# Kernel optimization log

Hardware: AMD Instinct MI355X
Metric: run time of the kernel (lower is better)

## Reference

```python
"""Two layers of a bidirectional hybrid encoder trunk with parallel head groups.

Each layer: pre-RMSNorm -> one combined input projection whose columns are
partitioned between (A) a Fourier token-mixing group (4 channel groups of 64)
and (B) a multi-head latent attention group (6 heads, low-rank q / kv latents,
decoupled shared rotary key, per-head QK RMSNorm, non-causal softmax over all
positions). Each group's output gets a branch RMSNorm, the two are concatenated
(256 + 768 = 1024) and mapped by one output projection into the residual.
Then pre-RMSNorm -> squared-ReLU MLP (hidden 4 * D_MODEL) -> residual.

Inputs: x (BATCH, SEQ, D_MODEL) float32, positions (BATCH, SEQ) int32,
per-layer parameters stacked on a leading DEPTH axis.
Output: (BATCH, SEQ, D_MODEL).
"""
import math
import jax, jax.numpy as jnp
from jax import lax

D_MODEL = 1024
BATCH = 16
SEQ = 2048
DEPTH = 2

F_GROUPS = 4
F_GROUP_DIM = 64
F_WIDTH = F_GROUPS * F_GROUP_DIM
N_HEADS = 6
Q_LORA = 256
KV_LORA = 256
QK_NOPE = 128
QK_ROPE = 64
V_DIM = 128
QK_DIM = QK_NOPE + QK_ROPE
A_WIDTH = N_HEADS * V_DIM
MIX_WIDTH = F_WIDTH + A_WIDTH
IN_WIDTH = F_WIDTH + Q_LORA + KV_LORA + QK_ROPE
ROPE_BASE = 10000.0
Q_BLOCK = 128
MAX_POS_OFFSET = 1024
D_FF = 4 * D_MODEL
EPS = 1e-6


def rms_norm(x, g):
    xf = x.astype(jnp.float32)
    y = xf * lax.rsqrt(jnp.mean(xf * xf, axis=-1, keepdims=True) + EPS)
    return (y * g.astype(jnp.float32)).astype(x.dtype)


def rotary_tables(positions):
    half = QK_ROPE // 2
    inv_freq = ROPE_BASE ** (-jnp.arange(half, dtype=jnp.float32) / half)
    ang = positions.astype(jnp.float32)[..., None] * inv_freq
    return jnp.cos(ang)[:, :, None, :], jnp.sin(ang)[:, :, None, :]


def apply_rotary(x, cos, sin):
    xf = x.astype(jnp.float32)
    x1, x2 = jnp.split(xf, 2, axis=-1)
    out = jnp.concatenate([x1 * cos - x2 * sin, x2 * cos + x1 * sin], axis=-1)
    return out.astype(x.dtype)


def fourier_mixer(u, w_fourier):
    b, s, _ = u.shape
    ug = u.reshape(b, s, F_GROUPS, F_GROUP_DIM).astype(jnp.float32)
    fr = jnp.real(jnp.fft.fft2(ug, axes=(1, 3), norm='ortho'))
    y = jnp.einsum('bsgc,gcd->bsgd', fr, w_fourier.astype(jnp.float32))
    return y.reshape(b, s, F_WIDTH).astype(u.dtype)


def dense_attention(q, k, v):
    b, s, h, dk = q.shape
    dv = v.shape[-1]
    nblk = s // Q_BLOCK
    scale = 1.0 / math.sqrt(dk)
    kf = jnp.transpose(k, (0, 2, 1, 3)).astype(jnp.float32)
    vf = jnp.transpose(v, (0, 2, 1, 3)).astype(jnp.float32)
    qb = jnp.transpose(q, (0, 2, 1, 3)).reshape(b, h, nblk, Q_BLOCK, dk)
    qb = jnp.transpose(qb, (2, 0, 1, 3, 4))

    def one_block(qblk):
        scores = jnp.einsum('bhqd,bhkd->bhqk', qblk.astype(jnp.float32), kf) * scale
        probs = jax.nn.softmax(scores, axis=-1)
        return jnp.einsum('bhqk,bhkd->bhqd', probs, vf)

    o = lax.map(one_block, qb)
    o = jnp.transpose(o, (1, 0, 3, 2, 4)).reshape(b, s, h, dv)
    return o.astype(q.dtype)


def mla_mixer(c_q, c_kv, k_pe, cos, sin, q_a_g, w_q_up, kv_a_g, w_kv_up, q_norm_g, k_norm_g):
    b, s, _ = c_q.shape
    q = (rms_norm(c_q, q_a_g) @ w_q_up).reshape(b, s, N_HEADS, QK_DIM)
    kv = (rms_norm(c_kv, kv_a_g) @ w_kv_up).reshape(b, s, N_HEADS, QK_NOPE + V_DIM)
    k_nope, v = kv[..., :QK_NOPE], kv[..., QK_NOPE:]
    k_pe_h = jnp.broadcast_to(k_pe[:, :, None, :], (b, s, N_HEADS, QK_ROPE))
    k = jnp.concatenate([k_nope, k_pe_h], axis=-1)
    q = rms_norm(q, q_norm_g)
    k = rms_norm(k, k_norm_g)
    q = jnp.concatenate([q[..., :QK_NOPE], apply_rotary(q[..., QK_NOPE:], cos, sin)], axis=-1)
    k = jnp.concatenate([k[..., :QK_NOPE], apply_rotary(k[..., QK_NOPE:], cos, sin)], axis=-1)
    o = dense_attention(q, k, v)
    return o.reshape(b, s, A_WIDTH)


def setup_inputs(seed: int = 0) -> dict:
    key = jax.random.key(seed)
    ks = jax.random.split(key, 18)
    f32 = jnp.float32

    def w(k, shape, fan_in):
        return jax.random.normal(k, shape, f32) * (fan_in ** -0.5)

    def gain(k, shape):
        return 1.0 + 0.05 * jax.random.normal(k, shape, f32)

    x = jax.random.normal(ks[0], (BATCH, SEQ, D_MODEL), f32)
    offsets = jax.random.randint(ks[1], (BATCH, 1), 0, MAX_POS_OFFSET, dtype=jnp.int32)
    positions = (jnp.arange(SEQ, dtype=jnp.int32)[None, :] + offsets).astype(jnp.int32)
    return {
        'x': x,
        'positions': positions,
        'attn_norm_g': gain(ks[2], (DEPTH, D_MODEL)),
        'w_in': w(ks[3], (DEPTH, D_MODEL, IN_WIDTH), D_MODEL),
        'w_fourier': w(ks[4], (DEPTH, F_GROUPS, F_GROUP_DIM, F_GROUP_DIM), F_GROUP_DIM),
        'q_a_g': gain(ks[5], (DEPTH, Q_LORA)),
        'w_q_up': w(ks[6], (DEPTH, Q_LORA, N_HEADS * QK_DIM), Q_LORA),
        'kv_a_g': gain(ks[7], (DEPTH, KV_LORA)),
        'w_kv_up': w(ks[8], (DEPTH, KV_LORA, N_HEADS * (QK_NOPE + V_DIM)), KV_LORA),
        'q_norm_g': gain(ks[9], (DEPTH, QK_DIM)),
        'k_norm_g': gain(ks[10], (DEPTH, QK_DIM)),
        'fourier_out_g': gain(ks[11], (DEPTH, F_WIDTH)),
        'attn_out_g': gain(ks[12], (DEPTH, A_WIDTH)),
        'w_out': w(ks[13], (DEPTH, MIX_WIDTH, D_MODEL), MIX_WIDTH),
        'mlp_norm_g': gain(ks[14], (DEPTH, D_MODEL)),
        'w_mlp_in': w(ks[15], (DEPTH, D_MODEL, D_FF), D_MODEL),
        'w_mlp_out': w(ks[16], (DEPTH, D_FF, D_MODEL), D_FF),
    }


def reference(x, positions, attn_norm_g, w_in, w_fourier, q_a_g, w_q_up, kv_a_g, w_kv_up,
              q_norm_g, k_norm_g, fourier_out_g, attn_out_g, w_out, mlp_norm_g,
              w_mlp_in, w_mlp_out):
    cos, sin = rotary_tables(positions)
    splits = [F_WIDTH, F_WIDTH + Q_LORA, F_WIDTH + Q_LORA + KV_LORA]
    for l in range(DEPTH):
        h = rms_norm(x, attn_norm_g[l])
        z = h @ w_in[l]
        z_f, c_q, c_kv, k_pe = jnp.split(z, splits, axis=-1)
        y_f = rms_norm(fourier_mixer(z_f, w_fourier[l]), fourier_out_g[l])
        y_a = rms_norm(mla_mixer(c_q, c_kv, k_pe, cos, sin, q_a_g[l], w_q_up[l], kv_a_g[l],
                                 w_kv_up[l], q_norm_g[l], k_norm_g[l]), attn_out_g[l])
        x = x + jnp.concatenate([y_f, y_a], axis=-1) @ w_out[l]
        hm = rms_norm(x, mlp_norm_g[l]) @ w_mlp_in[l]
        x = x + jnp.square(jax.nn.relu(hm)) @ w_mlp_out[l]
    return x
```

## Files before the change

kernel.hip:

```cpp
#include <hip/hip_runtime.h>
#include <cstdio>
#include <cstdint>

typedef unsigned short bf16_t;
typedef short bf16x8 __attribute__((ext_vector_type(8)));
typedef float f32x4 __attribute__((ext_vector_type(4)));
typedef unsigned u32x4 __attribute__((ext_vector_type(4)));
typedef unsigned u32x2 __attribute__((ext_vector_type(2)));
#define LAS __attribute__((address_space(3)))

constexpr int BATCH = 16, SEQ = 2048, DM = 1024, T = BATCH * SEQ, DEPTH = 2;
constexpr int FW = 256, QL = 256, KVL = 256, ROPE_D = 64, NOPE = 128, VD = 128, NH = 6, QKD = 192;
constexpr int INW = 832, INWP = 1024, QUPW = NH * QKD  , QUPWP = 1280, KVUPW = NH * 256  , AW = NH * VD  , FF = 4096;
constexpr float EPS = 1e-6f;
constexpr float QSCALE = 0.07216878364870322f * 1.4426950408889634f;
constexpr float DFT_NRM = 0.0027621358640099515f;

constexpr size_t MiB = 1u << 20;
constexpr size_t WS_CTL = 0;
constexpr size_t WS_W = 1 * MiB, LW = 22 * MiB;
constexpr size_t OW_IN = 0, OW_QUP = 2 * MiB, OW_KVUP = OW_QUP + 640 * 1024, OW_OUT = OW_KVUP + 768 * 1024, OW_MI = OW_OUT + 2 * MiB, OW_MO = OW_MI + 8 * MiB, OW_Y = OW_MO + 8 * MiB;
static_assert(OW_Y + 256 * 1024 <= LW, "layer weight block");
constexpr size_t WS_F = 45 * MiB;
constexpr size_t WS_SSQX = 61 * MiB;
constexpr size_t WS_SSQCQ = 63 * MiB, WS_SSQCKV = WS_SSQCQ + 512 * 1024;
constexpr size_t WS_XB = 64 * MiB;
constexpr size_t WS_MIX = 128 * MiB;
constexpr size_t WS_Q = 192 * MiB;
constexpr size_t WS_K = 264 * MiB;
constexpr size_t WS_V = 336 * MiB;
constexpr size_t WS_PQ = 384 * MiB;
constexpr size_t WS_UT = 416 * MiB;
constexpr size_t WS_H = 192 * MiB;
constexpr size_t WS_CQ = 448 * MiB, WS_CKV = 464 * MiB;
constexpr size_t WS_KPE = 480 * MiB;
constexpr size_t WS_ROPE = 484 * MiB;
constexpr size_t WS_SSQPE = 492 * MiB;
constexpr size_t WS_SSQA = WS_SSQPE + 256 * 1024;
constexpr size_t WS_RSTD = 494 * MiB;
constexpr size_t WS_END = 495 * MiB;
constexpr size_t WS_KRAW = 384 * MiB;
constexpr size_t WS_S = 384 * MiB;

__device__ __forceinline__ unsigned f2bf(float f) { unsigned u = __builtin_bit_cast(unsigned, f); return (u + 0x7fffu + ((u >> 16) & 1u)) >> 16; }
__device__ __forceinline__ unsigned pk2(float lo, float hi) { return f2bf(lo) | (f2bf(hi) << 16); }
__device__ __forceinline__ float bf2f(bf16_t h) { return __builtin_bit_cast(float, (unsigned)h << 16); }
__device__ __forceinline__ float add_xor32(float v) { auto rr = __builtin_amdgcn_permlane32_swap(__float_as_uint(v), __float_as_uint(v), false, false); return __uint_as_float(rr[0]) + __uint_as_float(rr[1]); }
__device__ __forceinline__ float add_xor16(float v) { return v + __uint_as_float(__builtin_amdgcn_ds_swizzle(__float_as_uint(v), 0x401F)); }
__device__ __forceinline__ float add_xor1(float v) { return v + __uint_as_float(__builtin_amdgcn_ds_swizzle(__float_as_uint(v), 0x041F)); }
__device__ __forceinline__ float wave_sum(float v) {
#pragma unroll
    for (int o = 1; o < 64; o <<= 1) v += __shfl_xor(v, o);
    return v;
}

struct Params {
    const float* x; const int* pos; const float* in[15];
    float* out; unsigned char* ws; int ph_lo, ph_hi, sub, pad;
};
enum { I_ANG = 0, I_WIN, I_WF, I_QAG, I_WQUP, I_KVAG, I_WKVUP, I_QNG, I_KNG, I_FOG, I_AOG, I_WOUT, I_MNG, I_WMI, I_WMO };

namespace pg8 {
#define PG8_LAS __attribute__((address_space(3)))
typedef unsigned short bf16_t;
typedef short bf16x8 __attribute__((ext_vector_type(8)));
typedef float f32x4 __attribute__((ext_vector_type(4)));
typedef unsigned u32x4 __attribute__((ext_vector_type(4)));
constexpr int BM = 256, BK = 64, HALF = 128, HTB = HALF * BK * 2  , STAGE_BYTES = 8 * HTB, NXCD = 8, WGM = 8;

__host__ __device__ __forceinline__ int lds_byte(int r, int c) { const int st = (r >> 4) * 2 + (c >> 5), rr = r & 15, cc = c & 31, ob = rr * 64 + cc * 2; return st * 1024 + (ob ^ (((ob >> 9) & 1) << 5)); }
__host__ __device__ __forceinline__ void stage_rc(int b, int& R, int& C) { const int st = b / 1024, sb = b % 1024, swz = sb ^ (((sb >> 9) & 1) << 5); R = (st >> 1) * 16 + swz / 64; C = (st & 1) * 32 + (swz % 64) / 2; }
__host__ __device__ __forceinline__ int perm32(int rho) { const int n = rho >> 4, i = rho & 15; return 8 * (i >> 2) + 4 * n + (i & 3); }

struct Unit { int pm, pn; };
struct Gemm { const bf16_t* A; const bf16_t* Bt; int M, N, K; };

struct StaticOrder {
    int nM, nN, nwg, G, c;
    __host__ __device__ void init(int M, int N, int G_, int c_) { nM = M / BM; nN = N / BM; nwg = nM * nN; G = G_; c = c_; }
    __host__ __device__ bool next(int i, Unit& u) const {
        const long L = (long)i * G + c; if (L >= nwg) return false;
        int wgid = (int)L; { const int q = nwg / NXCD, r = nwg % NXCD, xcd = wgid % NXCD, off = wgid / NXCD; wgid = (xcd < r ? xcd * (q + 1) : r * (q + 1) + (xcd - r) * q) + off; }
        const int nig = WGM * nN, gid = wgid / nig, fm = gid * WGM, gsz = (nM - fm) < WGM ? (nM - fm) : WGM;
        u.pm = fm + ((wgid % nig) % gsz); u.pn = (wgid % nig) / gsz; return true;
    }
    __device__ __forceinline__ void a_ready(const Unit&) const {}
    __device__ __forceinline__ void done(const Unit&) const {}
};

template <class Epi, class Sched, bool ALIGN_EPI = false, bool SP2 = false>
__device__ __forceinline__ void gemm_phase(PG8_LAS unsigned char* lds, const Gemm g, const Sched& S, const Epi& E, const int tid) {
    const int wid = __builtin_amdgcn_readfirstlane(tid >> 6), lane = tid & 63, wr = wid >> 2, wc = wid & 3, fr = lane & 15, fq = lane >> 4;
    int K_ = g.K; asm volatile("" : "+s"(K_));
    const int K = K_, nt = K / BK;
    unsigned voffA[2], voffB[2];
#pragma unroll
    for (int i = 0; i < 2; ++i) { int R, C; stage_rc(tid * 16 + i * 8192, R, C); const int Rb = Epi::PERM ? ((R & ~31) + perm32(R & 31)) : R;
        voffA[i] = (unsigned)(R * K + C) * 2u; voffB[i] = (unsigned)(Rb * K + C) * 2u; }
    const size_t kstep = (size_t)(BK * 2);
    const size_t hstep = (size_t)HALF * K * 2;
    const size_t tstep = 2 * hstep;
    const unsigned ldsw = (unsigned)wid * 1024u;
    const int aoff = lds_byte(wr * 64 + fr, fq * 8), boff = lds_byte(wc * 32 + fr, fq * 8);
#define PG8_SA(b, h) (((b) * 2 + (h)) * HTB)
#define PG8_SB(b, h) ((4 + (b) * 2 + (h)) * HTB)
#define PG8_STAGE(bufoff, gbase, voff) do { _Pragma("unroll") for (int _i = 0; _i < 2; ++_i) \
        __builtin_amdgcn_global_load_lds((const unsigned*)((const char*)(gbase) + (voff)[_i]), (PG8_LAS unsigned*)(lds + (bufoff) + ldsw + _i * 8192), 16, 0, 0); } while (0)
#define PG8_LDA(dst, b, h) do { _Pragma("unroll") for (int m = 0; m < 4; ++m) _Pragma("unroll") for (int k = 0; k < 2; ++k) dst[m][k] = *(const PG8_LAS bf16x8*)(lds + PG8_SA(b, h) + aoff + m * 2048 + k * 1024); } while (0)
#define PG8_LDB(dst, b, h) do { _Pragma("unroll") for (int n = 0; n < 2; ++n) _Pragma("unroll") for (int k = 0; k < 2; ++k) dst[n][k] = *(const PG8_LAS bf16x8*)(lds + PG8_SB(b, h) + boff + n * 2048 + k * 1024); } while (0)
#define PG8_MMA(ai, bj, At, Bt) do { __builtin_amdgcn_s_setprio(1); _Pragma("unroll") for (int m = 0; m < 4; ++m) _Pragma("unroll") for (int n = 0; n < 2; ++n) _Pragma("unroll") for (int k = 0; k < 2; ++k) \
        acc[ai][bj][m][n] = __builtin_amdgcn_mfma_f32_16x16x32_bf16(Bt[n][k], At[m][k], acc[ai][bj][m][n], 0, 0, 0); __builtin_amdgcn_s_setprio(0); } while (0)
#define PG8_WAIT_V(n) asm volatile("s_waitcnt vmcnt(" #n ")" ::: "memory")
#define PG8_WAIT_L(n) asm volatile("s_waitcnt lgkmcnt(" #n ")" ::: "memory")
#define PG8_BAR __builtin_amdgcn_s_barrier()
#define PG8_SCHED __builtin_amdgcn_sched_barrier(0)
    Unit cur, nxt; int ui = 0;
    if (!S.next(0, cur)) return;
    f32x4 acc[2][2][4][2];
#pragma unroll
    for (int a = 0; a < 2; ++a)
#pragma unroll
        for (int b = 0; b < 2; ++b)
#pragma unroll
            for (int m = 0; m < 4; ++m)
#pragma unroll
                for (int n = 0; n < 2; ++n) acc[a][b][m][n] = (f32x4){0.f, 0.f, 0.f, 0.f};
    bf16x8 At[4][2], B0[2][2], B1[2][2];
    const char* cA = (const char*)g.A + (size_t)cur.pm * tstep; const char* cB = (const char*)g.Bt + (size_t)cur.pn * tstep;
    S.a_ready(cur);
    if constexpr (SP2) {
        PG8_STAGE(PG8_SB(0, 0), cB, voffB); PG8_STAGE(PG8_SB(0, 1), cB + hstep, voffB); PG8_STAGE(PG8_SA(0, 0), cA, voffA); PG8_STAGE(PG8_SA(0, 1), cA + hstep, voffA);
        if (wr == 1) PG8_BAR;
        PG8_WAIT_V(2); PG8_BAR;
        PG8_STAGE(PG8_SB(1, 0), cB + kstep, voffB); PG8_STAGE(PG8_SA(1, 0), cA + kstep, voffA); PG8_STAGE(PG8_SB(1, 1), cB + hstep + kstep, voffB);
        PG8_WAIT_V(6); PG8_BAR;
    } else {
        PG8_STAGE(PG8_SB(0, 0), cB, voffB); PG8_STAGE(PG8_SA(0, 0), cA, voffA); PG8_STAGE(PG8_SB(0, 1), cB + hstep, voffB); PG8_STAGE(PG8_SA(0, 1), cA + hstep, voffA);
        if (wr == 1) PG8_BAR;
        PG8_WAIT_V(4); PG8_BAR;
        PG8_STAGE(PG8_SB(1, 0), cB + kstep, voffB); PG8_STAGE(PG8_SA(1, 0), cA + kstep, voffA); PG8_STAGE(PG8_SB(1, 1), cB + hstep + kstep, voffB);
        PG8_WAIT_V(6); PG8_BAR;
    }
    for (;;) {
        const bool has_next = S.next(ui + 1, nxt);
        const char* nA = has_next ? (const char*)g.A + (size_t)nxt.pm * tstep : cA; const char* nB = has_next ? (const char*)g.Bt + (size_t)nxt.pn * tstep : cB;
        for (int t = 0; t < nt; t += 2) {
            const bool last = (t == nt - 2);
            const char* a1 = cA + (size_t)(t + 1) * kstep;
            const char* a2 = last ? nA : cA + (size_t)(t + 2) * kstep; const char* b2 = last ? nB : cB + (size_t)(t + 2) * kstep;
            const char* a3 = a2 + kstep; const char* b3 = b2 + kstep;
            if (last && has_next) S.a_ready(nxt);
            if constexpr (SP2) {
            PG8_LDB(B0, 0, 0); PG8_LDB(B1, 0, 1); PG8_SCHED; PG8_LDA(At, 0, 0); PG8_STAGE(PG8_SA(1, 1), a1 + hstep, voffA);
            PG8_WAIT_V(8); PG8_WAIT_L(0); PG8_BAR; PG8_MMA(0, 0, At, B0); PG8_MMA(0, 1, At, B1); PG8_BAR; PG8_SCHED;
            PG8_LDA(At, 0, 1); PG8_STAGE(PG8_SB(0, 0), b2, voffB); PG8_STAGE(PG8_SB(0, 1), b2 + hstep, voffB); PG8_STAGE(PG8_SA(0, 0), a2, voffA);
            PG8_WAIT_V(8); PG8_WAIT_L(0); PG8_BAR; PG8_MMA(1, 0, At, B0); PG8_MMA(1, 1, At, B1); PG8_BAR; PG8_SCHED;
            PG8_LDB(B0, 1, 0); PG8_LDB(B1, 1, 1); PG8_SCHED; PG8_LDA(At, 1, 0); PG8_STAGE(PG8_SA(0, 1), a2 + hstep, voffA);
            PG8_WAIT_V(8); PG8_WAIT_L(0); PG8_BAR; PG8_MMA(0, 0, At, B0); PG8_MMA(0, 1, At, B1); PG8_BAR; PG8_SCHED;
            PG8_LDA(At, 1, 1); PG8_STAGE(PG8_SB(1, 0), b3, voffB); PG8_STAGE(PG8_SB(1, 1), b3 + hstep, voffB); PG8_STAGE(PG8_SA(1, 0), a3, voffA);
            PG8_WAIT_V(8); PG8_WAIT_L(0); PG8_BAR; PG8_MMA(1, 0, At, B0); PG8_MMA(1, 1, At, B1); PG8_BAR; PG8_SCHED;
            } else {
            PG8_LDB(B0, 0, 0); PG8_SCHED; PG8_LDA(At, 0, 0); PG8_STAGE(PG8_SA(1, 1), a1 + hstep, voffA);
            PG8_WAIT_L(8); PG8_BAR; PG8_WAIT_L(0); PG8_MMA(0, 0, At, B0); PG8_BAR; PG8_SCHED;
            PG8_LDB(B1, 0, 1); PG8_STAGE(PG8_SB(0, 0), b2, voffB);
            PG8_BAR; PG8_WAIT_L(0); PG8_MMA(0, 1, At, B1); PG8_BAR;
            PG8_LDA(At, 0, 1); PG8_STAGE(PG8_SA(0, 0), a2, voffA);
            PG8_BAR; PG8_WAIT_L(0); PG8_MMA(1, 0, At, B0); PG8_BAR; PG8_SCHED;
            PG8_STAGE(PG8_SB(0, 1), b2 + hstep, voffB);
            PG8_WAIT_V(6); PG8_BAR; PG8_MMA(1, 1, At, B1); PG8_BAR;
            PG8_LDB(B0, 1, 0); PG8_SCHED; PG8_LDA(At, 1, 0); PG8_STAGE(PG8_SA(0, 1), a2 + hstep, voffA);
            PG8_WAIT_L(8); PG8_BAR; PG8_WAIT_L(0); PG8_MMA(0, 0, At, B0); PG8_BAR; PG8_SCHED;
            PG8_LDB(B1, 1, 1); PG8_STAGE(PG8_SB(1, 0), b3, voffB);
            PG8_BAR; PG8_WAIT_L(0); PG8_MMA(0, 1, At, B1); PG8_BAR;
            PG8_LDA(At, 1, 1); PG8_STAGE(PG8_SA(1, 0), a3, voffA);
            PG8_BAR; PG8_WAIT_L(0); PG8_MMA(1, 0, At, B0); PG8_BAR; PG8_SCHED;
            PG8_STAGE(PG8_SB(1, 1), b3 + hstep, voffB);
            PG8_WAIT_V(6); PG8_BAR; PG8_MMA(1, 1, At, B1); PG8_BAR;
            }
            if constexpr (Epi::MIDK > 0) { if (t + 2 == Epi::MIDK) E.midk(acc, cur, wr, fr); }
        }
        if constexpr (ALIGN_EPI) { if (wr == 0) PG8_BAR; }
        if constexpr (!Epi::AFTER_DRAIN) { E(acc, cur, wr, wc, fr, fq); S.done(cur); }
        if (!has_next) break;
#pragma unroll
        for (int a = 0; a < 2; ++a)
#pragma unroll
            for (int b = 0; b < 2; ++b)
#pragma unroll
                for (int m = 0; m < 4; ++m)
#pragma unroll
                    for (int n = 0; n < 2; ++n) acc[a][b][m][n] = (f32x4){0.f, 0.f, 0.f, 0.f};
        cur = nxt; cA = nA; cB = nB; ++ui;
        if constexpr (ALIGN_EPI) { if (wr == 1) PG8_BAR; }
    }
    PG8_WAIT_V(0);
    if constexpr (!ALIGN_EPI) { if (wr == 0) PG8_BAR; }
    PG8_BAR;
    if constexpr (Epi::AFTER_DRAIN) { E.fused(acc, cur, wr, wc, fr, fq, lds, wid, lane); S.done(cur); }
#undef PG8_SA
#undef PG8_SB
#undef PG8_STAGE
#undef PG8_LDA
#undef PG8_LDB
#undef PG8_MMA
#undef PG8_WAIT_V
#undef PG8_WAIT_L
#undef PG8_BAR
#undef PG8_SCHED
}
}

namespace pg8 {
__device__ __forceinline__ unsigned cvt_pk_bf16(float lo, float hi) { unsigned r; asm volatile("v_cvt_pk_bf16_f32 %0, %1, %2" : "=v"(r) : "v"(lo), "v"(hi)); return r; }
__device__ __forceinline__ u32x4 pack8(const f32x4 a, const f32x4 b) { u32x4 w; w.x = cvt_pk_bf16(a[0], a[1]); w.y = cvt_pk_bf16(a[2], a[3]); w.z = cvt_pk_bf16(b[0], b[1]); w.w = cvt_pk_bf16(b[2], b[3]); return w; }
__device__ __forceinline__ float sum4(const f32x4 a) { return (a[0] + a[1]) + (a[2] + a[3]); }
__device__ __forceinline__ float ssq4(const f32x4 a) { return (a[0] * a[0] + a[1] * a[1]) + (a[2] * a[2] + a[3] * a[3]); }
__device__ __forceinline__ float rstd16(const float* p, float invn) { const f32x4* q = (const f32x4*)p; const f32x4 a = q[0], b = q[1], c = q[2], d = q[3]; return rsqrtf(((sum4(a) + sum4(b)) + (sum4(c) + sum4(d))) * invn + 1e-6f); }
__device__ __forceinline__ float rstd4(const float* p, float invn) { const f32x4 a = *(const f32x4*)p; return rsqrtf(sum4(a) * invn + 1e-6f); }
__device__ __forceinline__ float fq_sum(float s) { return add_xor32(add_xor16(s)); }

struct EpiMlpIn { static constexpr bool PERM = true, AFTER_DRAIN = false; static constexpr int MIDK = 0;
    const float* ssqx; bf16_t* H;
    __device__ __forceinline__ void operator()(const f32x4 (&acc)[2][2][4][2], const Unit& u, int wr, int wc, int fr, int fq) const {
        const int row0 = u.pm * BM + wr * 64 + fr, col0 = u.pn * BM + wc * 32 + 8 * fq;
#pragma unroll
        for (int ai = 0; ai < 2; ++ai)
#pragma unroll
            for (int m = 0; m < 4; ++m) { const int row = row0 + ai * HALF + m * 16; const float rs = rstd16(ssqx + (size_t)row * 16, 1.f / 1024.f);
                bf16_t* rowp = H + (size_t)row * 4096 + col0;
#pragma unroll
                for (int bj = 0; bj < 2; ++bj) { f32x4 v0 = acc[ai][bj][m][0] * rs, v1 = acc[ai][bj][m][1] * rs;
#pragma unroll
                    for (int i = 0; i < 4; ++i) { const float a = fmaxf(v0[i], 0.f), b = fmaxf(v1[i], 0.f); v0[i] = a * a; v1[i] = b * b; }
                    *(u32x4*)(rowp + bj * HALF) = pack8(v0, v1); } asm volatile("" ::: "memory"); }
    }
};
template <int MIDK_> struct EpiRes { static constexpr bool PERM = true, AFTER_DRAIN = false; static constexpr int MIDK = MIDK_;
    const float* xold; float* xnew; bf16_t* XB; float* ssqx; const float* ssqa;
    __device__ __forceinline__ void midk(f32x4 (&acc)[2][2][4][2], const Unit& u, int wr, int fr) const {
#pragma unroll
        for (int ai = 0; ai < 2; ++ai)
#pragma unroll
            for (int m = 0; m < 4; ++m) { const int row = u.pm * BM + ai * HALF + wr * 64 + m * 16 + fr; const f32x4 a = *(const f32x4*)(ssqa + (size_t)row * 8), b = *(const f32x4*)(ssqa + (size_t)row * 8 + 4);
                const float rs = rsqrtf((sum4(a) + (b[0] + b[1])) * (1.f / 768.f) + 1e-6f);
#pragma unroll
                for (int bj = 0; bj < 2; ++bj)
#pragma unroll
                    for (int n = 0; n < 2; ++n) acc[ai][bj][m][n] *= rs; asm volatile("" ::: "memory"); }
    }
    __device__ __forceinline__ void operator()(const f32x4 (&acc)[2][2][4][2], const Unit& u, int wr, int wc, int fr, int fq) const {
        const int row0 = u.pm * BM + wr * 64 + fr, col0 = u.pn * BM + wc * 32 + 8 * fq;
#pragma unroll
        for (int ai = 0; ai < 2; ++ai)
#pragma unroll
            for (int m = 0; m < 4; ++m) { const int row = row0 + ai * HALF + m * 16; float s = 0.f;
#pragma unroll
                for (int bj = 0; bj < 2; ++bj) { const size_t off = (size_t)row * 1024 + col0 + bj * HALF;
                    const f32x4 o0 = *(const f32x4*)(xold + off) + acc[ai][bj][m][0], o1 = *(const f32x4*)(xold + off + 4) + acc[ai][bj][m][1];
                    *(f32x4*)(xnew + off) = o0; *(f32x4*)(xnew + off + 4) = o1; *(u32x4*)(XB + off) = pack8(o0, o1); s += ssq4(o0) + ssq4(o1); }
                s = fq_sum(s); if (fq == 0) ssqx[(size_t)row * 16 + u.pn * 4 + wc] = s; asm volatile("" ::: "memory"); }
    }
};
struct EpiIn { static constexpr bool PERM = true, AFTER_DRAIN = false; static constexpr int MIDK = 0;
    const float* ssqx; bf16_t *UT, *CQ, *CKV, *KPE; float *ssqcq, *ssqckv, *ssqpe;
    __device__ __forceinline__ void operator()(const f32x4 (&acc)[2][2][4][2], const Unit& u, int wr, int wc, int fr, int fq) const {
        const int row0 = u.pm * BM + wr * 64 + fr, c0 = wc * 32 + 8 * fq, pn = u.pn;
#pragma unroll
        for (int ai = 0; ai < 2; ++ai)
#pragma unroll
            for (int m = 0; m < 4; ++m) { const int row = row0 + ai * HALF + m * 16; const float rs = rstd16(ssqx + (size_t)row * 16, 1.f / 1024.f);
                if (pn == 0) { const int b = row >> 11, s = row & 2047; bf16_t* base = UT + ((size_t)(b * 256 + c0)) * 2048 + s;
#pragma unroll
                    for (int bj = 0; bj < 2; ++bj)
#pragma unroll
                        for (int n = 0; n < 2; ++n)
#pragma unroll
                            for (int i = 0; i < 4; ++i) base[(size_t)(bj * HALF + 4 * n + i) * 2048] = (bf16_t)(cvt_pk_bf16(acc[ai][bj][m][n][i] * rs, 0.f) & 0xffffu);
                } else if (pn < 3) { bf16_t* dst = (pn == 1 ? CQ : CKV) + (size_t)row * 256 + c0; float s = 0.f;
#pragma unroll
                    for (int bj = 0; bj < 2; ++bj) { const f32x4 v0 = acc[ai][bj][m][0] * rs, v1 = acc[ai][bj][m][1] * rs; *(u32x4*)(dst + bj * HALF) = pack8(v0, v1); s += ssq4(v0) + ssq4(v1); }
                    s = fq_sum(s); if (fq == 0) (pn == 1 ? ssqcq : ssqckv)[(size_t)row * 4 + wc] = s;
                } else if (wc < 2) { const f32x4 v0 = acc[ai][0][m][0] * rs, v1 = acc[ai][0][m][1] * rs; *(u32x4*)(KPE + (size_t)row * 64 + c0) = pack8(v0, v1);
                    float s = fq_sum(ssq4(v0) + ssq4(v1)); if (fq == 0) ssqpe[(size_t)row * 2 + wc] = s; } asm volatile("" ::: "memory"); }
    }
};
struct EpiDft { static constexpr bool PERM = true, AFTER_DRAIN = false; static constexpr int MIDK = 0;
    bf16_t* PQ;
    __device__ __forceinline__ void operator()(const f32x4 (&acc)[2][2][4][2], const Unit& u, int wr, int wc, int fr, int fq) const {
        const int pq = u.pm >> 3, sp0 = (u.pm & 7) * 256 + wr * 64 + fr, b = u.pn;
#pragma unroll
        for (int ai = 0; ai < 2; ++ai)
#pragma unroll
            for (int m = 0; m < 4; ++m) { bf16_t* rowp = PQ + ((size_t)(b * 2048 + sp0 + ai * HALF + m * 16)) * 512 + pq * 256 + wc * 32 + 8 * fq;
#pragma unroll
                for (int bj = 0; bj < 2; ++bj) *(u32x4*)(rowp + bj * HALF) = pack8(acc[ai][bj][m][0], acc[ai][bj][m][1]); asm volatile("" ::: "memory"); }
    }
};
struct EpiQ { static constexpr bool PERM = true, AFTER_DRAIN = false; static constexpr int MIDK = 0;
    const float* ssqcq; bf16_t* Q;
    __device__ __forceinline__ void operator()(const f32x4 (&acc)[2][2][4][2], const Unit& u, int wr, int wc, int fr, int fq) const {
        const int row0 = u.pm * BM + wr * 64 + fr, col0 = u.pn * BM + wc * 32 + 8 * fq;
#pragma unroll
        for (int ai = 0; ai < 2; ++ai)
#pragma unroll
            for (int m = 0; m < 4; ++m) { const int row = row0 + ai * HALF + m * 16; const float rs = rstd4(ssqcq + (size_t)row * 4, 1.f / 256.f);
                bf16_t* rowp = Q + (size_t)row * 1152 + col0;
#pragma unroll
                for (int bj = 0; bj < 2; ++bj) if (col0 + bj * HALF < 1152) *(u32x4*)(rowp + bj * HALF) = pack8(acc[ai][bj][m][0] * rs, acc[ai][bj][m][1] * rs); asm volatile("" ::: "memory"); }
    }
};
}

namespace pg8 {
typedef float f32x2 __attribute__((ext_vector_type(2)));
#define PG8_EPI_BAR() do { asm volatile("s_waitcnt lgkmcnt(0)" ::: "memory"); __builtin_amdgcn_s_barrier(); asm volatile("" ::: "memory"); } while (0)
struct EpiKV { static constexpr bool PERM = true, AFTER_DRAIN = false; static constexpr int MIDK = 0;
    const float *ssqckv, *ssqpe, *gk, *rope; const bf16_t* KPE; bf16_t *K, *V; PG8_LAS float* xch;
    __device__ __forceinline__ void operator()(const f32x4 (&acc)[2][2][4][2], const Unit& u, int wr, int wc, int fr, int fq) const {
        const int h = u.pn, row0 = u.pm * BM + wr * 64 + fr, c0 = wc * 32 + 8 * fq;
        float rck[2][4];
#pragma unroll
        for (int ai = 0; ai < 2; ++ai)
#pragma unroll
            for (int m = 0; m < 4; ++m) { const int row = row0 + ai * HALF + m * 16; const float rc = rstd4(ssqckv + (size_t)row * 4, 1.f / 256.f); rck[ai][m] = rc;
                const f32x4 v0 = acc[ai][0][m][0] * rc, v1 = acc[ai][0][m][1] * rc; const float s = fq_sum(ssq4(v0) + ssq4(v1));
                if (fq == 0) xch[(ai * HALF + wr * 64 + m * 16 + fr) * 4 + wc] = s; }
        PG8_EPI_BAR();
        const f32x4 g0 = *(const f32x4*)(gk + c0), g1 = *(const f32x4*)(gk + c0 + 4);
        const int i0 = 2 * (4 * wc + fq);
        const f32x2 gp1 = *(const f32x2*)(gk + 128 + i0), gp2 = *(const f32x2*)(gk + 160 + i0);
#pragma unroll
        for (int ai = 0; ai < 2; ++ai)
#pragma unroll
            for (int m = 0; m < 4; ++m) { const int row = row0 + ai * HALF + m * 16, rowt = ai * HALF + wr * 64 + m * 16 + fr;
                const f32x4 part = *(const PG8_LAS f32x4*)(xch + rowt * 4); const f32x2 pe2 = *(const f32x2*)(ssqpe + (size_t)row * 2);
                const float rc = rck[ai][m], rk = rsqrtf((sum4(part) + (pe2[0] + pe2[1])) * (1.f / 192.f) + 1e-6f), rr = rc * rk;
                *(u32x4*)(K + (size_t)row * 1152 + h * 192 + c0) = pack8(acc[ai][0][m][0] * rr * g0, acc[ai][0][m][1] * rr * g1);
                *(u32x4*)(V + (size_t)row * 768 + h * 128 + c0) = pack8(acc[ai][1][m][0] * rc, acc[ai][1][m][1] * rc);
                const unsigned a = *(const unsigned*)(KPE + (size_t)row * 64 + i0), b = *(const unsigned*)(KPE + (size_t)row * 64 + 32 + i0);
                const f32x2 cs = *(const f32x2*)(rope + (size_t)row * 64 + i0), sn = *(const f32x2*)(rope + (size_t)row * 64 + 32 + i0);
                const float x1a = __builtin_bit_cast(float, a << 16) * rk * gp1[0], x1b = __builtin_bit_cast(float, a & 0xffff0000u) * rk * gp1[1];
                const float x2a = __builtin_bit_cast(float, b << 16) * rk * gp2[0], x2b = __builtin_bit_cast(float, b & 0xffff0000u) * rk * gp2[1];
                *(unsigned*)(K + (size_t)row * 1152 + h * 192 + 128 + i0) = cvt_pk_bf16(x1a * cs[0] - x2a * sn[0], x1b * cs[1] - x2b * sn[1]);
                *(unsigned*)(K + (size_t)row * 1152 + h * 192 + 160 + i0) = cvt_pk_bf16(x2a * cs[0] + x1a * sn[0], x2b * cs[1] + x1b * sn[1]);
                asm volatile("" ::: "memory"); }
    }
};
struct EpiY { static constexpr bool PERM = true, AFTER_DRAIN = false; static constexpr int MIDK = 0;
    bf16_t* MIX; PG8_LAS float* xch;
    __device__ __forceinline__ void operator()(const f32x4 (&acc)[2][2][4][2], const Unit& u, int wr, int wc, int fr, int fq) const {
        const int row0 = u.pm * BM + wr * 64 + fr, c0 = wc * 32 + 8 * fq;
#pragma unroll
        for (int ai = 0; ai < 2; ++ai)
#pragma unroll
            for (int m = 0; m < 4; ++m) { float s = 0.f;
#pragma unroll
                for (int bj = 0; bj < 2; ++bj) s += ssq4(acc[ai][bj][m][0]) + ssq4(acc[ai][bj][m][1]);
                s = fq_sum(s); if (fq == 0) xch[(ai * HALF + wr * 64 + m * 16 + fr) * 4 + wc] = s; }
        PG8_EPI_BAR();
#pragma unroll
        for (int ai = 0; ai < 2; ++ai)
#pragma unroll
            for (int m = 0; m < 4; ++m) { const int row = row0 + ai * HALF + m * 16, rowt = ai * HALF + wr * 64 + m * 16 + fr;
                const f32x4 part = *(const PG8_LAS f32x4*)(xch + rowt * 4); const float rf = rsqrtf(sum4(part) * (1.f / 256.f) + 1e-6f);
                bf16_t* rowp = MIX + (size_t)row * 1024 + 768 + c0;
#pragma unroll
                for (int bj = 0; bj < 2; ++bj) *(u32x4*)(rowp + bj * HALF) = pack8(acc[ai][bj][m][0] * rf, acc[ai][bj][m][1] * rf);
                asm volatile("" ::: "memory"); }
    }
};
}

namespace att {
using f32x16 = __attribute__((ext_vector_type(16))) float;
using s16x4 = __attribute__((ext_vector_type(4))) short;
constexpr int NW = 8, QBLK = 32, KVBLK = 64, LDQ = 1152, LDK = 1152, LDV = 768;
constexpr int SHM_V = KVBLK * 128 * 2, SHM_K = KVBLK * 192 * 2;
constexpr int OFF_V = 0, OFF_K = 2 * SHM_V, OFF_WS = OFF_K + 2 * SHM_K, ATT_LDS = OFF_WS + NW * 64 * 4;
constexpr float THR = 8.f;
__device__ __forceinline__ int k_st(int key, int cc) { const int d0 = cc >> 1, hh = cc & 1; return d0 * 2048 + ((key * 32 + ((hh ^ ((key >> 3) & 1)) * 16)) ^ ((d0 & 1) * 64)); }
#define SBAR() __builtin_amdgcn_sched_barrier(0)
__device__ __forceinline__ int crow(int r, int hi) { return (r & 3) + 8 * (r >> 2) + 4 * hi; }
__device__ __forceinline__ unsigned cvtpk(float lo, float hi) { unsigned r; asm volatile("v_cvt_pk_bf16_f32 %0, %1, %2" : "=v"(r) : "v"(lo), "v"(hi)); return r; }

__device__ __forceinline__ void partialSM(f32x16& p0, f32x16& p1, float& m_reg, float& mn, float& alpha) {
  float pmax = p0[0];
#pragma unroll
  for (int r = 1; r < 16; ++r) pmax = fmaxf(pmax, p0[r]);
#pragma unroll
  for (int r = 0; r < 16; ++r) pmax = fmaxf(pmax, p1[r]);
  { auto rr = __builtin_amdgcn_permlane32_swap(__float_as_uint(pmax), __float_as_uint(pmax), false, false);
    pmax = fmaxf(__uint_as_float(rr[0]), __uint_as_float(rr[1])); }
  if (__builtin_expect(__all(pmax - m_reg <= THR), 1)) { mn = m_reg; alpha = 1.f; }
  else { mn = fmaxf(m_reg, pmax); alpha = __builtin_amdgcn_exp2f(m_reg - mn); m_reg = mn; }
#pragma unroll
  for (int r = 0; r < 16; ++r) p0[r] = p0[r] - mn;
#pragma unroll
  for (int r = 0; r < 16; ++r) p1[r] = p1[r] - mn;
#pragma unroll
  for (int r = 0; r < 16; ++r) p0[r] = __builtin_amdgcn_exp2f(p0[r]);
}
__device__ __forceinline__ void finishSM(f32x16& p0, f32x16& p1, float alpha, float& l_reg, bf16x8& pa0, bf16x8& pa1, bf16x8& pa2, bf16x8& pa3) {
#pragma unroll
  for (int r = 0; r < 16; ++r) p1[r] = __builtin_amdgcn_exp2f(p1[r]);
  float ps = 0;
#pragma unroll
  for (int r = 0; r < 16; ++r) ps += p0[r];
#pragma unroll
  for (int r = 0; r < 16; ++r) ps += p1[r];
  { auto rr = __builtin_amdgcn_permlane32_swap(__float_as_uint(ps), __float_as_uint(ps), false, false);
    ps = __uint_as_float(rr[0]) + __uint_as_float(rr[1]); }
  l_reg = l_reg * alpha + ps;
#define PK4(P, BASE, OUT) do { unsigned a0 = cvtpk(P[BASE + 0], P[BASE + 1]), a1 = cvtpk(P[BASE + 2], P[BASE + 3]);   \
    unsigned b0 = cvtpk(P[BASE + 4], P[BASE + 5]), b1 = cvtpk(P[BASE + 6], P[BASE + 7]);                              \
    auto r0 = __builtin_amdgcn_permlane32_swap(a0, b0, false, false); auto r1 = __builtin_amdgcn_permlane32_swap(a1, b1, false, false); \
    u32x4 w = {r0[0], r1[0], r0[1], r1[1]}; OUT = *reinterpret_cast<bf16x8*>(&w); } while (0)
  PK4(p0, 0, pa0); PK4(p0, 8, pa1); PK4(p1, 0, pa2); PK4(p1, 8, pa3);
#undef PK4
}
__device__ __forceinline__ void qkt(f32x16& p0, f32x16& p1, const LAS char* Ks, const bf16x8* qr, int kb) {
  p0 = f32x16{}; p1 = f32x16{};
  const LAS char* ke = Ks + kb; const LAS char* ko = Ks + (kb ^ 64);
#pragma unroll
  for (int d0 = 0; d0 < 12; ++d0) { const LAS char* a = (d0 & 1) ? ko : ke;
    const bf16x8 b0 = *(const LAS bf16x8*)(a + d0 * 2048);
    const bf16x8 b1 = *(const LAS bf16x8*)(a + d0 * 2048 + 1024);
    p0 = __builtin_amdgcn_mfma_f32_32x32x16_bf16(b0, qr[d0], p0, 0, 0, 0);
    p1 = __builtin_amdgcn_mfma_f32_32x32x16_bf16(b1, qr[d0], p1, 0, 0, 0); }
}
__device__ __forceinline__ int v_st(int k, int c) { const int kk = (k & ~0xC) | ((k & 4) << 1) | ((k & 8) >> 1); return ((kk >> 3) * 4 + (c >> 5)) * 512 + ((kk & 7) * 32 + (c & 31)) * 2; }
__device__ __forceinline__ int v_rd_base(int lane) { return ((lane & 3) << 3) | (((lane >> 2) & 3) << 6) | (((lane >> 4) & 1) << 5) | (((lane >> 5) & 1) << 8); }
constexpr int v_rd_off(int d0, int ks, int half) { return d0 * 512 + ks * 4096 + half * 2048; }
template <int OFF> __device__ __forceinline__ s16x4 tr_read(int vb) {
  s16x4 r; asm volatile("ds_read_b64_tr_b16 %0, %1 offset:%2" : "=&v"(r) : "v"(vb), "i"(OFF) : "memory"); return r;
}
template <int D0> __device__ __forceinline__ void pv_one(f32x16& od, int vb, bf16x8 pa0, bf16x8 pa1, bf16x8 pa2, bf16x8 pa3) {
  const s16x4 l0 = tr_read<v_rd_off(D0, 0, 0)>(vb), h0 = tr_read<v_rd_off(D0, 0, 1)>(vb), l1 = tr_read<v_rd_off(D0, 1, 0)>(vb), h1 = tr_read<v_rd_off(D0, 1, 1)>(vb);
  const s16x4 l2 = tr_read<v_rd_off(D0, 2, 0)>(vb), h2 = tr_read<v_rd_off(D0, 2, 1)>(vb), l3 = tr_read<v_rd_off(D0, 3, 0)>(vb), h3 = tr_read<v_rd_off(D0, 3, 1)>(vb);
  asm volatile("s_waitcnt lgkmcnt(0)" ::: "memory"); SBAR();
#define PK(L, H) (bf16x8){L[0], L[1], L[2], L[3], H[0], H[1], H[2], H[3]}
  od = __builtin_amdgcn_mfma_f32_32x32x16_bf16(pa0, PK(l0, h0), od, 0, 0, 0);
  od = __builtin_amdgcn_mfma_f32_32x32x16_bf16(pa1, PK(l1, h1), od, 0, 0, 0);
  od = __builtin_amdgcn_mfma_f32_32x32x16_bf16(pa2, PK(l2, h2), od, 0, 0, 0);
  od = __builtin_amdgcn_mfma_f32_32x32x16_bf16(pa3, PK(l3, h3), od, 0, 0, 0);
#undef PK
}
__device__ __forceinline__ void pv_d0(f32x16* o, int vb, bf16x8 pa0, bf16x8 pa1, bf16x8 pa2, bf16x8 pa3) {
  pv_one<0>(o[0], vb, pa0, pa1, pa2, pa3); pv_one<1>(o[1], vb, pa0, pa1, pa2, pa3); pv_one<2>(o[2], vb, pa0, pa1, pa2, pa3); pv_one<3>(o[3], vb, pa0, pa1, pa2, pa3);
}

__device__ __forceinline__ void attn_unit(const bf16_t* __restrict__ Qb, const bf16_t* __restrict__ Kh, const bf16_t* __restrict__ Vh, bf16_t* __restrict__ Ob, float* __restrict__ ssq,
                                          const float* __restrict__ gq, const float* __restrict__ rope, LAS char* lds, const int tid) {
  const int wid = tid >> 6, lane = tid & 63, r32 = lane & 31, hi = lane >> 5;
  LAS char* V_lds = lds + OFF_V; LAS char* K_lds = lds + OFF_K;
  LAS float* wsf = (LAS float*)(lds + OFF_WS) + wid * 64; LAS float* li_l = wsf; LAS float* al_l = wsf + 32;
  float m_reg = -1e30f, l_reg = 0; f32x16 o[4] = {}; bf16x8 qr[12];
  {
    const bf16_t* Qw = Qb + (long)(wid * QBLK + r32) * LDQ + hi * 8;
    bf16x8 raw[12]; float ss = 0.f;
#pragma unroll
    for (int d0 = 0; d0 < 12; ++d0) raw[d0] = *reinterpret_cast<const bf16x8*>(Qw + d0 * 16);
#pragma unroll
    for (int d0 = 0; d0 < 12; ++d0)
#pragma unroll
      for (int j = 0; j < 8; ++j) { const float v = bf2f((bf16_t)raw[d0][j]); ss += v * v; }
    ss = add_xor32(ss);
    const float rq = rsqrtf(ss * (1.f / 192.f) + EPS) * QSCALE;
    const float* rp = rope + (long)(wid * QBLK + r32) * 64 + hi * 8;
#pragma unroll
    for (int d0 = 0; d0 < 8; ++d0) { const f32x4 g0 = *(const f32x4*)(gq + d0 * 16 + hi * 8), g1 = *(const f32x4*)(gq + d0 * 16 + hi * 8 + 4); float v[8];
#pragma unroll
      for (int j = 0; j < 8; ++j) v[j] = bf2f((bf16_t)raw[d0][j]) * rq * (j < 4 ? g0[j] : g1[j - 4]);
      u32x4 w = {cvtpk(v[0], v[1]), cvtpk(v[2], v[3]), cvtpk(v[4], v[5]), cvtpk(v[6], v[7])}; qr[d0] = *reinterpret_cast<bf16x8*>(&w);
      if (d0 & 1) asm volatile("" ::: "memory"); }
#pragma unroll
    for (int dd = 0; dd < 2; ++dd) {
      const f32x4 ga0 = *(const f32x4*)(gq + 128 + dd * 16 + hi * 8), ga1 = *(const f32x4*)(gq + 128 + dd * 16 + hi * 8 + 4);
      const f32x4 gb0 = *(const f32x4*)(gq + 160 + dd * 16 + hi * 8), gb1 = *(const f32x4*)(gq + 160 + dd * 16 + hi * 8 + 4);
      const f32x4 c0 = *(const f32x4*)(rp + dd * 16), c1 = *(const f32x4*)(rp + dd * 16 + 4), s0 = *(const f32x4*)(rp + 32 + dd * 16), s1 = *(const f32x4*)(rp + 32 + dd * 16 + 4);
      float o1[8], o2[8];
#pragma unroll
      for (int j = 0; j < 8; ++j) { const float x1 = bf2f((bf16_t)raw[8 + dd][j]) * rq * (j < 4 ? ga0[j] : ga1[j - 4]), x2 = bf2f((bf16_t)raw[10 + dd][j]) * rq * (j < 4 ? gb0[j] : gb1[j - 4]);
        const float c = j < 4 ? c0[j] : c1[j - 4], s = j < 4 ? s0[j] : s1[j - 4]; o1[j] = x1 * c - x2 * s; o2[j] = x2 * c + x1 * s; }
      u32x4 w1 = {cvtpk(o1[0], o1[1]), cvtpk(o1[2], o1[3]), cvtpk(o1[4], o1[5]), cvtpk(o1[6], o1[7])}; qr[8 + dd] = *reinterpret_cast<bf16x8*>(&w1);
      u32x4 w2 = {cvtpk(o2[0], o2[1]), cvtpk(o2[2], o2[3]), cvtpk(o2[4], o2[5]), cvtpk(o2[6], o2[7])}; qr[10 + dd] = *reinterpret_cast<bf16x8*>(&w2);
      asm volatile("" ::: "memory");
    }
  }
  int t1 = tid; asm volatile("" : "+v"(t1));
  const int sr = t1 >> 4, sc = (t1 & 15) * 8, vst0 = v_st(sr, sc), vst1 = v_st(32 + sr, sc);
  int kgo[3], kst[3];
#pragma unroll
  for (int i = 0; i < 3; ++i) { const int c = t1 + 512 * i, rest = c >> 3, key2 = rest / 6, cch = rest - key2 * 6, key = key2 * 2 + ((c >> 2) & 1), cc = cch * 4 + (c & 3); kgo[i] = key * LDK + cc * 8; kst[i] = k_st(key, cc); }
  const int kb = (t1 & 31) * 32 + ((((t1 >> 5) & 1) ^ ((t1 >> 3) & 1)) * 16);
  const int vb0 = (int)(unsigned)(size_t)V_lds + v_rd_base(t1 & 63);
  bf16x8 sv0, sv1, sk0, sk1, sk2;
#define SLOAD(k0) do { sv0 = *reinterpret_cast<const bf16x8*>(&Vh[(long)((k0) + sr) * LDV + sc]); sv1 = *reinterpret_cast<const bf16x8*>(&Vh[(long)((k0) + 32 + sr) * LDV + sc]); \
    sk0 = *reinterpret_cast<const bf16x8*>(&Kh[(long)(k0) * LDK + kgo[0]]); sk1 = *reinterpret_cast<const bf16x8*>(&Kh[(long)(k0) * LDK + kgo[1]]); sk2 = *reinterpret_cast<const bf16x8*>(&Kh[(long)(k0) * LDK + kgo[2]]); } while (0)
#define SWRITE(b) do { *(LAS bf16x8*)(V_lds + (b) * SHM_V + vst0) = sv0; *(LAS bf16x8*)(V_lds + (b) * SHM_V + vst1) = sv1; \
    *(LAS bf16x8*)(K_lds + (b) * SHM_K + kst[0]) = sk0; *(LAS bf16x8*)(K_lds + (b) * SHM_K + kst[1]) = sk1; *(LAS bf16x8*)(K_lds + (b) * SHM_K + kst[2]) = sk2; } while (0)
#define SWAIT() asm volatile("s_waitcnt vmcnt(0)" ::: "memory")
#define RESC(a) do { if (__any((a) < 1.f)) { if (hi == 0) al_l[r32] = (a); asm volatile("s_waitcnt lgkmcnt(0)" ::: "memory"); \
    _Pragma("unroll") for (int d = 0; d < 4; ++d) _Pragma("unroll") for (int r = 0; r < 16; ++r) o[d][r] *= al_l[crow(r, hi)]; } } while (0)
  f32x16 pA0, pA1, pB0, pB1; float mnA, mnB, alA, alB; bf16x8 pa0, pa1, pa2, pa3; constexpr int NT = SEQ / KVBLK;
  SLOAD(0); SWAIT(); SWRITE(0); __syncthreads();
  qkt(pA0, pA1, K_lds, qr, kb); partialSM(pA0, pA1, m_reg, mnA, alA);
  SLOAD(KVBLK); SWAIT(); SWRITE(1); __syncthreads();
  for (int j = 1; j + 1 < NT; j += 2) {
    SBAR(); qkt(pB0, pB1, K_lds + SHM_K, qr, kb);
    finishSM(pA0, pA1, alA, l_reg, pa0, pa1, pa2, pa3); SBAR();
    SLOAD((j + 1) * KVBLK); SBAR();
    pv_d0(o, vb0, pa0, pa1, pa2, pa3); partialSM(pB0, pB1, m_reg, mnB, alB);
    __syncthreads(); SWAIT(); SWRITE(0);
    RESC(alB); __syncthreads();
    SBAR(); qkt(pA0, pA1, K_lds, qr, kb);
    finishSM(pB0, pB1, alB, l_reg, pa0, pa1, pa2, pa3); SBAR();
    SLOAD((j + 2) * KVBLK); SBAR();
    pv_d0(o, vb0 + SHM_V, pa0, pa1, pa2, pa3); partialSM(pA0, pA1, m_reg, mnA, alA);
    __syncthreads(); SWAIT(); SWRITE(1);
    RESC(alA); __syncthreads();
  }
  SBAR(); qkt(pB0, pB1, K_lds + SHM_K, qr, kb);
  finishSM(pA0, pA1, alA, l_reg, pa0, pa1, pa2, pa3); SBAR();
  pv_d0(o, vb0, pa0, pa1, pa2, pa3); partialSM(pB0, pB1, m_reg, mnB, alB);
  __syncthreads(); RESC(alB);
  finishSM(pB0, pB1, alB, l_reg, pa0, pa1, pa2, pa3); SBAR();
  pv_d0(o, vb0 + SHM_V, pa0, pa1, pa2, pa3);
  if (hi == 0) li_l[r32] = l_reg;
  __syncthreads();
  { int t2 = tid; asm volatile("" : "+v"(t2));
  const int wid = t2 >> 6, lane = t2 & 63, r32 = lane & 31, hi = lane >> 5;
  LAS float* li_l = (LAS float*)(lds + OFF_WS) + wid * 64;
  LAS bf16_t* stg = (LAS bf16_t*)(lds + wid * 8192);
#pragma unroll
  for (int r = 0; r < 16; ++r) { const int orow = crow(r, hi); const float rl = __builtin_amdgcn_rcpf(li_l[orow]);
#pragma unroll
    for (int d0 = 0; d0 < 4; ++d0) stg[orow * 128 + d0 * 32 + r32] = (bf16_t)(cvtpk(o[d0][r] * rl, 0.f) & 0xffffu); }
  asm volatile("s_waitcnt lgkmcnt(0)" ::: "memory");
  { const int row = lane >> 1, half = lane & 1; const LAS u32x4* src = (const LAS u32x4*)(stg + row * 128 + half * 64); float s = 0.f;
    bf16_t* orow = Ob + (long)(wid * QBLK + row) * 1024 + half * 64;
#pragma unroll
    for (int i = 0; i < 8; ++i) { const u32x4 v = src[i]; *(u32x4*)(orow + i * 8) = v;
#pragma unroll
      for (int e = 0; e < 4; ++e) { const float a = __builtin_bit_cast(float, v[e] << 16), b = __builtin_bit_cast(float, v[e] & 0xffff0000u); s += a * a + b * b; } }
    s = add_xor1(s);
    if (half == 0) ssq[(long)(wid * QBLK + row) * 8] = s; }
  }
  __syncthreads();
#undef SLOAD
#undef SWRITE
#undef SWAIT
#undef RESC
}
#undef SBAR
}

constexpr int NWAVES = 8, MK_THREADS = NWAVES * 64;
constexpr int MK_LDS = 147456, XCH_OFF = 131072, MISC_OFF = XCH_OFF + 4096, CW_BAR = 4096, CTL_ZERO_BYTES = 65536;

__device__ __forceinline__ void tr_item(const float* W, int K, int N, int koff, const float* g1, const float* g2, int ksplit, bf16_t* WT, LAS float* scr, int item, int lane) {
    const int nblk = N / 32, kb = item / nblk, nb = item % nblk, k0 = 64 * kb, n0 = 32 * nb;
#pragma unroll 8
    for (int i = 0; i < 32; ++i) {
        const int kk = 2 * i + (lane >> 5), kp = k0 + kk, ks = (kp + koff) & (K - 1);
        const float g = g1 ? (kp < ksplit ? g1[kp] : g2[kp - ksplit]) : 1.f;
        scr[kk * 33 + (lane & 31)] = W[(size_t)ks * N + n0 + (lane & 31)] * g;
    }
    asm volatile("s_waitcnt lgkmcnt(0)" ::: "memory");
    const int c = lane & 7;
#pragma unroll
    for (int j = 0; j < 4; ++j) {
        const int n = (lane >> 3) + 8 * j; const LAS float* s = scr + (8 * c) * 33 + n;
        u32x4 o; o.x = pk2(s[0 * 33], s[1 * 33]); o.y = pk2(s[2 * 33], s[3 * 33]); o.z = pk2(s[4 * 33], s[5 * 33]); o.w = pk2(s[6 * 33], s[7 * 33]);
        *(u32x4*)(WT + (size_t)(n0 + n) * K + k0 + 8 * c) = o;
    }
    asm volatile("s_waitcnt lgkmcnt(0)" ::: "memory");
}

__device__ __forceinline__ void phase_prologue(const Params& p, LAS unsigned char* lds, const int tid) {
    const int lane = tid & 63, wave = tid >> 6;
    const int G = gridDim.x, gw = blockIdx.x * NWAVES + wave, NGW = G * NWAVES;
    const int gt = blockIdx.x * MK_THREADS + tid, NGT = G * MK_THREADS;
    LAS float* tab = (LAS float*)lds;
    LAS float* scr = (LAS float*)(lds + 8192 + wave * 8704);
    for (int j = tid; j < 2048; j += MK_THREADS) tab[j] = cospif((float)j * (1.0f / 1024.0f));
    __syncthreads();
    unsigned char* ws = p.ws;
    {
        constexpr int I_IN = 16 * 26, I_QU = 4 * 36, I_KV = 4 * 48, I_OUT = 16 * 32, I_MI = 16 * 128, I_MO = 64 * 32, I_L = I_IN + I_QU + I_KV + I_OUT + I_MI + I_MO;
        for (int it = gw; it < DEPTH * I_L; it += NGW) {
            const int l = it / I_L; int r = it % I_L; unsigned char* wl = ws + WS_W + (size_t)l * LW;
            if (r < I_IN) { tr_item(p.in[I_WIN] + (size_t)l * DM * INW, DM, INW, 0, p.in[I_ANG] + l * DM, nullptr, DM, (bf16_t*)(wl + OW_IN), scr, r, lane); continue; } r -= I_IN;
            if (r < I_QU) { tr_item(p.in[I_WQUP] + (size_t)l * QL * QUPW, QL, QUPW, 0, p.in[I_QAG] + l * QL, nullptr, QL, (bf16_t*)(wl + OW_QUP), scr, r, lane); continue; } r -= I_QU;
            if (r < I_KV) { tr_item(p.in[I_WKVUP] + (size_t)l * KVL * KVUPW, KVL, KVUPW, 0, p.in[I_KVAG] + l * KVL, nullptr, KVL, (bf16_t*)(wl + OW_KVUP), scr, r, lane); continue; } r -= I_KV;
            if (r < I_OUT) { tr_item(p.in[I_WOUT] + (size_t)l * DM * DM, DM, DM, FW, p.in[I_AOG] + l * AW, p.in[I_FOG] + l * FW, AW, (bf16_t*)(wl + OW_OUT), scr, r, lane); continue; } r -= I_OUT;
            if (r < I_MI) { tr_item(p.in[I_WMI] + (size_t)l * DM * FF, DM, FF, 0, p.in[I_MNG] + l * DM, nullptr, DM, (bf16_t*)(wl + OW_MI), scr, r, lane); continue; } r -= I_MI;
            tr_item(p.in[I_WMO] + (size_t)l * FF * DM, FF, DM, 0, nullptr, nullptr, FF, (bf16_t*)(wl + OW_MO), scr, r, lane);
        }
    }
    {
        constexpr int C_IN = (INWP - INW) * DM / 8, C_QU = (QUPWP - QUPW) * QL / 8, C_L = C_IN + C_QU;
        for (int i = gt; i < DEPTH * C_L; i += NGT) {
            const int l = i / C_L, r = i % C_L; unsigned char* wl = ws + WS_W + (size_t)l * LW;
            u32x4* dst = (r < C_IN) ? (u32x4*)(wl + OW_IN + (size_t)INW * DM * 2) + r : (u32x4*)(wl + OW_QUP + (size_t)QUPW * QL * 2) + (r - C_IN);
            *dst = (u32x4){0u, 0u, 0u, 0u};
        }
    }
    {
        bf16_t* F = (bf16_t*)(ws + WS_F);
        for (int ci = gt; ci < 4096 * 256; ci += NGT) {
            const int r = ci >> 8, s0 = (ci & 255) * 8, pq = r >> 11, sp = r & 2047, sh = pq ? 1536 : 0;
            float v[8];
#pragma unroll
            for (int e = 0; e < 8; ++e) v[e] = tab[(sp * (s0 + e) + sh) & 2047];
            u32x4 o; o.x = pk2(v[0], v[1]); o.y = pk2(v[2], v[3]); o.z = pk2(v[4], v[5]); o.w = pk2(v[6], v[7]);
            *(u32x4*)(F + (size_t)r * 2048 + s0) = o;
        }
    }
    {
        for (int i = gt; i < DEPTH * 256 * 512; i += NGT) {
            const int l = i / (256 * 512), r = i % (256 * 512), n = r >> 9, k = r & 511, g = n >> 6, d = n & 63, pq = k >> 8, g2 = (k >> 6) & 3, c = k & 63;
            float acc = 0.f;
            if (g2 == g) {
                const float* wf = p.in[I_WF] + ((size_t)(l * 4 + g) * 64) * 64 + d;
                const int sh = pq ? 1536 : 0;
                for (int c2 = 0; c2 < 64; ++c2) acc += tab[((((c * c2) & 63) * 32) + sh) & 2047] * wf[(size_t)c2 * 64];
                acc *= pq ? -DFT_NRM : DFT_NRM;
            }
            ((bf16_t*)(ws + WS_W + (size_t)l * LW + OW_Y))[r] = (bf16_t)f2bf(acc);
        }
    }
    {
        bf16_t* XB = (bf16_t*)(ws + WS_XB); float* SSQ = (float*)(ws + WS_SSQX);
        for (int m = gw; m < T; m += NGW) {
            const f32x4* xr = (const f32x4*)(p.x + (size_t)m * DM) + lane; f32x4 v[4]; float s = 0.f;
#pragma unroll
            for (int j = 0; j < 4; ++j) { v[j] = xr[64 * j]; s += (v[j].x * v[j].x + v[j].y * v[j].y) + (v[j].z * v[j].z + v[j].w * v[j].w); }
            s = wave_sum(s);
            u32x2* o8 = (u32x2*)(XB + (size_t)m * DM) + lane;
#pragma unroll
            for (int j = 0; j < 4; ++j) o8[64 * j] = (u32x2){pk2(v[j].x, v[j].y), pk2(v[j].z, v[j].w)};
            if (lane < 16) SSQ[(size_t)m * 16 + lane] = lane == 0 ? s : 0.f;
        }
    }
    {
        float* R = (float*)(ws + WS_ROPE);
        for (int i = gt; i < T * 32; i += NGT) {
            const int row = i >> 5, j = i & 31;
            const float inv = powf(10000.0f, -(float)j * (1.0f / 32.0f));
            const float ang = (float)p.pos[row] * inv;
            R[(size_t)row * 64 + j] = cosf(ang); R[(size_t)row * 64 + 32 + j] = sinf(ang);
        }
    }
}

#define XB_TMO      128
#define XB_XCNT(j)  (256  + 64 * (j))
#define XB_XSUB(j)  (1280 + 64 * (j))
#define XB_XGEN(j)  (2304 + 64 * (j))
#define XB_TOP      3328
#define XB_TOPGEN   3392
#define XCD_BAR_WORDS 3456
#define XB_SPIN_CAP (1u << 18)

__device__ __forceinline__ unsigned xb_ld(unsigned* p)              { return __hip_atomic_load(p, __ATOMIC_RELAXED, __HIP_MEMORY_SCOPE_AGENT); }
__device__ __forceinline__ unsigned xb_add(unsigned* p, unsigned v) { return __hip_atomic_fetch_add(p, v, __ATOMIC_RELAXED, __HIP_MEMORY_SCOPE_AGENT); }
__device__ __forceinline__ unsigned xb_xcc_id() { return (unsigned)__builtin_amdgcn_s_getreg((3 << 11) | 20) & 0xFu; }
#define XB_SPIN(cond, bar) do { unsigned _sp = 0; while (cond) { __builtin_amdgcn_s_sleep(1); \
    if ((++_sp & 255u) == 0u) { if (xb_ld(&(bar)[XB_TMO])) break; if (_sp > XB_SPIN_CAP) { atomicAdd(&(bar)[XB_TMO], 1u); break; } } } } while (0)

struct XcdBarrier {
    unsigned* bar; unsigned x;
    volatile LAS unsigned* st;
};

__device__ __forceinline__ XcdBarrier xcd_barrier_post(unsigned* bar, volatile LAS unsigned* st) {
    XcdBarrier b; b.bar = bar; b.x = xb_xcc_id(); b.st = st;
    if (threadIdx.x == 0) (void)xb_add(&bar[XB_XCNT(b.x)], 1u);
    return b;
}
__device__ __forceinline__ void xcd_barrier_complete(unsigned* bar, unsigned x, unsigned& nloc, unsigned& nx) {
    const unsigned G = gridDim.x * gridDim.y * gridDim.z;
    unsigned sum, cnt, mine, sp = 0u;
    for (;;) {
        sum = 0u; cnt = 0u; mine = 0u;
#pragma unroll
        for (unsigned j = 0; j < 16; ++j) { const unsigned c = xb_ld(&bar[XB_XCNT(j)]); sum += c; cnt += (c > 0u) ? 1u : 0u; mine = (j == x) ? c : mine; }
        if (sum == G) break;
        __builtin_amdgcn_s_sleep(1);
        if ((++sp & 255u) == 0u) { if (xb_ld(&bar[XB_TMO])) break; if (sp > XB_SPIN_CAP) { atomicAdd(&bar[XB_TMO], 1u); break; } }
    }
    nloc = mine > 0u ? mine : 1u; nx = cnt > 0u ? cnt : 1u;
}

__device__ __forceinline__ void xcd_barrier(const XcdBarrier& b) {
    asm volatile("s_waitcnt vmcnt(0)" ::: "memory");
    __syncthreads();
    if (threadIdx.x == 0) {
        unsigned* bar = b.bar;
        __builtin_amdgcn_s_waitcnt(0);
        unsigned nloc = b.st[0], nx = b.st[1];
        if (nloc == 0u) { xcd_barrier_complete(bar, b.x, nloc, nx); b.st[0] = nloc; b.st[1] = nx; }
        const unsigned old = xb_add(&bar[XB_XSUB(b.x)], 1u);
        const unsigned gen = old / nloc;
        if (old + 1u == (gen + 1u) * nloc) {
            __builtin_amdgcn_fence(__ATOMIC_RELEASE, "agent");
            asm volatile("s_waitcnt vmcnt(0)" ::: "memory");
            const unsigned og = xb_add(&bar[XB_TOP], 1u);
            const unsigned tg = og / nx;
            if (og + 1u == (tg + 1u) * nx) xb_add(&bar[XB_TOPGEN], 1u);
            else XB_SPIN(xb_ld(&bar[XB_TOPGEN]) == tg, bar);
            __builtin_amdgcn_fence(__ATOMIC_ACQUIRE, "agent");
            xb_add(&bar[XB_XGEN(b.x)], 1u);
            asm volatile("s_waitcnt vmcnt(0)" ::: "memory");
        } else {
            XB_SPIN(xb_ld(&bar[XB_XGEN(b.x)]) == gen, bar);
            __builtin_amdgcn_fence(__ATOMIC_ACQUIRE, "agent");
            asm volatile("s_waitcnt vmcnt(0)" ::: "memory");
        }
    }
    __syncthreads();
}

constexpr int N_PHASES = 1 + 6 * DEPTH;
#ifndef PHM
#define PHM 0xffff
#endif
__global__ void __launch_bounds__(MK_THREADS, 2) mk(Params p) {
    extern __shared__ __attribute__((aligned(16))) unsigned char lds_raw[];
    LAS unsigned char* lds = (LAS unsigned char*)lds_raw;
    const int G = gridDim.x, bid = blockIdx.x;
#define BP(off) ((bf16_t*)(ws + (off)))
#define FP(off) ((float*)(ws + (off)))
    volatile LAS unsigned* MISC = (volatile LAS unsigned*)(lds + MISC_OFF);
    if (threadIdx.x < 32) MISC[threadIdx.x] = 0u;
    __syncthreads();
    const XcdBarrier bar = xcd_barrier_post((unsigned*)(p.ws + WS_CTL) + CW_BAR, MISC + 8);
    if (p.ph_lo == 0) {
        phase_prologue(p, lds, threadIdx.x);
        if (p.ph_hi > 1) xcd_barrier(bar);
    }
    for (int ph = p.ph_lo < 1 ? 1 : p.ph_lo; ph < p.ph_hi; ++ph) {
        int tid = threadIdx.x; asm volatile("" : "+v"(tid));
        unsigned char* ws; { unsigned long long w_ = (unsigned long long)p.ws; asm volatile("" : "+s"(w_)); ws = (unsigned char*)(__attribute__((address_space(1))) unsigned char*)w_; }
        {
            const int l = (ph - 1) / 6, s = (ph - 1) % 6;
            unsigned char* wl = ws + WS_W + (size_t)l * LW;
            pg8::StaticOrder S;
            if (s == 0 && ((PHM & 1) != 0)) {
                pg8::Gemm g{BP(WS_XB), (const bf16_t*)(wl + OW_IN), T, INWP, DM}; S.init(T, INWP, G, bid);
                pg8::EpiIn E{FP(WS_SSQX), BP(WS_UT), BP(WS_CQ), BP(WS_CKV), BP(WS_KPE), FP(WS_SSQCQ), FP(WS_SSQCKV), FP(WS_SSQPE)};
                pg8::gemm_phase<pg8::EpiIn, pg8::StaticOrder, true, true>(lds, g, S, E, tid);
            } else if (s == 1 && ((PHM & 2) != 0)) {
                if ((p.sub & 1) && ((PHM & 64) != 0)) { pg8::Gemm g{BP(WS_F), BP(WS_UT), 4096, 4096, 2048}; S.init(4096, 4096, G, bid); pg8::EpiDft E{BP(WS_PQ)};
                    pg8::gemm_phase<pg8::EpiDft, pg8::StaticOrder, true, true>(lds, g, S, E, tid); }
                if ((p.sub & 2) && ((PHM & 128) != 0)) { pg8::Gemm g{BP(WS_CQ), (const bf16_t*)(wl + OW_QUP), T, QUPWP, QL}; S.init(T, QUPWP, G, bid); pg8::EpiQ E{FP(WS_SSQCQ), BP(WS_Q)};
                    pg8::gemm_phase<pg8::EpiQ, pg8::StaticOrder, true, true>(lds, g, S, E, tid); }
                if ((p.sub & 4) && ((PHM & 512) != 0)) { pg8::Gemm g{BP(WS_CKV), (const bf16_t*)(wl + OW_KVUP), T, KVUPW, KVL}; S.init(T, KVUPW, G, bid);
                    pg8::EpiKV E{FP(WS_SSQCKV), FP(WS_SSQPE), p.in[I_KNG] + l * QKD, FP(WS_ROPE), BP(WS_KPE), BP(WS_K), BP(WS_V), (LAS float*)(lds + XCH_OFF)};
                    pg8::gemm_phase<pg8::EpiKV, pg8::StaticOrder, true, true>(lds, g, S, E, tid); }
            } else if (s == 2 && ((PHM & 4) != 0)) {
                if ((p.sub & 1) && ((PHM & 1024) != 0)) {
                    const int vcu = (G % 8 == 0) ? (bid % 8) * (G / 8) + bid / 8 : bid;
                    for (int ui = vcu; ui < BATCH * NH * 8; ui += G) { const int bh = ui >> 3, qb = ui & 7, b = bh / NH, h = bh - b * NH; const size_t row0 = (size_t)b * SEQ + qb * 256;
                        att::attn_unit(BP(WS_Q) + row0 * QUPW + h * QKD, BP(WS_K) + (size_t)b * SEQ * QUPW + h * QKD, BP(WS_V) + (size_t)b * SEQ * AW + h * VD, BP(WS_MIX) + row0 * 1024 + h * VD,
                                       FP(WS_SSQA) + row0 * 8 + h, p.in[I_QNG] + l * QKD, FP(WS_ROPE) + row0 * 64, (LAS char*)lds, tid); }
                }
                if ((p.sub & 2) && ((PHM & 2048) != 0)) { pg8::Gemm g{BP(WS_PQ), (const bf16_t*)(wl + OW_Y), T, 256, 512}; S.init(T, 256, G, bid);
                    pg8::EpiY E{BP(WS_MIX), (LAS float*)(lds + XCH_OFF)};
                    pg8::gemm_phase<pg8::EpiY, pg8::StaticOrder, true, true>(lds, g, S, E, tid); }
            } else if (s == 3 && ((PHM & 8) != 0)) {
                pg8::Gemm g{BP(WS_MIX), (const bf16_t*)(wl + OW_OUT), T, DM, DM}; S.init(T, DM, G, bid);
                pg8::EpiRes<12> E{l == 0 ? p.x : p.out, p.out, BP(WS_XB), FP(WS_SSQX), FP(WS_SSQA)};
                pg8::gemm_phase<pg8::EpiRes<12>, pg8::StaticOrder, true, true>(lds, g, S, E, tid);
            } else if (s == 4 && ((PHM & 16) != 0)) {
                pg8::Gemm g{BP(WS_XB), (const bf16_t*)(wl + OW_MI), T, FF, DM}; S.init(T, FF, G, bid);
                pg8::EpiMlpIn E{FP(WS_SSQX), BP(WS_H)};
                pg8::gemm_phase<pg8::EpiMlpIn, pg8::StaticOrder, true, true>(lds, g, S, E, tid);
            } else if ((PHM & 32) != 0) {
                pg8::Gemm g{BP(WS_H), (const bf16_t*)(wl + OW_MO), T, DM, FF}; S.init(T, DM, G, bid);
                pg8::EpiRes<0> E{p.out, p.out, BP(WS_XB), FP(WS_SSQX), nullptr};
                pg8::gemm_phase<pg8::EpiRes<0>, pg8::StaticOrder, true, true>(lds, g, S, E, tid);
            }
        }
        if (ph + 1 < p.ph_hi) xcd_barrier(bar); else __syncthreads();
    }
}


extern "C" void kernel_launch(void* const* d_in, const int* in_sizes, int n_in, void* d_out, int out_size, void* d_ws, size_t ws_size, hipStream_t stream) {
    static int grid = 0;
    if (grid == 0) {
        if (n_in != 17 || in_sizes[0] != T * DM || out_size != T * DM || ws_size < WS_END) {
            fprintf(stderr, "kernel_launch: shape/workspace mismatch: n_in %d in0 %d out %d ws %zu (need %zu)\n", n_in, n_in > 0 ? in_sizes[0] : -1, out_size, ws_size, (size_t)WS_END);
            grid = -1; return; }
        if (hipFuncSetAttribute((const void*)mk, hipFuncAttributeMaxDynamicSharedMemorySize, MK_LDS) != hipSuccess) { fprintf(stderr, "kernel_launch: hipFuncSetAttribute failed\n"); grid = -1; return; }
        int dev = 0, cus = 0, per_cu = 0;
        if (hipGetDevice(&dev) != hipSuccess || hipDeviceGetAttribute(&cus, hipDeviceAttributeMultiprocessorCount, dev) != hipSuccess) { fprintf(stderr, "kernel_launch: device query failed\n"); grid = -1; return; }
        if (hipOccupancyMaxActiveBlocksPerMultiprocessor(&per_cu, (const void*)mk, MK_THREADS, MK_LDS) != hipSuccess || per_cu < 1) { fprintf(stderr, "kernel_launch: occupancy query says %d blocks per CU\n", per_cu); grid = -1; return; }
        grid = cus;
    }
    if (grid < 0) return;
    Params p{};
    p.x = (const float*)d_in[0]; p.pos = (const int*)d_in[1];
    for (int i = 0; i < 15; ++i) p.in[i] = (const float*)d_in[2 + i];
    p.out = (float*)d_out; p.ws = (unsigned char*)d_ws; p.ph_lo = 0; p.ph_hi = N_PHASES; p.sub = 7; p.pad = 0;
    if (hipMemsetAsync((char*)d_ws + WS_CTL, 0, CTL_ZERO_BYTES, stream) != hipSuccess) { fprintf(stderr, "kernel_launch: hipMemsetAsync failed\n"); return; }
    hipLaunchKernelGGL(mk, dim3(grid), dim3(MK_THREADS), MK_LDS, stream, p);
    const hipError_t le = hipPeekAtLastError();
    if (le != hipSuccess) fprintf(stderr, "kernel_launch: launch failed: %s (grid %d)\n", hipGetErrorName(le), grid);
}
```

Baseline: 2.620 ms.

## Compact row sum-of-squares partials, move k_pe rotary into input-projection epilogue

The residual epilogue now reduces its per-wave sum-of-squares partials through LDS and writes one value per 256-column tile, so ssqx shrinks from 16 to 4 floats per row. Later epilogues read these through a batched rstd8 helper that issues all loads before the rsqrt. The rotary embedding and k-norm gain on the shared key are applied once in the input-projection epilogue, with the weight columns permuted at pack time to match. The KV epilogue then only rescales the pre-rotated key instead of recomputing rotary per head. It also prefetches xold, drops per-iteration memory clobbers, and adds a debug phase-duplication hook that is off by default.

```diff
diff --git a/kernel.hip b/kernel.hip
--- a/kernel.hip
+++ b/kernel.hip
@@ -219,56 +219,84 @@
 __device__ __forceinline__ float rstd4(const float* p, float invn) { const f32x4 a = *(const f32x4*)p; return rsqrtf(sum4(a) * invn + 1e-6f); }
 __device__ __forceinline__ float fq_sum(float s) { return add_xor32(add_xor16(s)); }
 
+#define PG8_EPI_BAR() do { asm volatile("s_waitcnt lgkmcnt(0)" ::: "memory"); __builtin_amdgcn_s_barrier(); asm volatile("" ::: "memory"); } while (0)
+typedef float f32x2 __attribute__((ext_vector_type(2)));
+typedef unsigned u32x2 __attribute__((ext_vector_type(2)));
+__device__ __forceinline__ void rstd8(float (&rs)[2][4], const float* part, int row0, float invn) {
+    f32x4 t[2][4];
+#pragma unroll
+    for (int ai = 0; ai < 2; ++ai)
+#pragma unroll
+        for (int m = 0; m < 4; ++m) t[ai][m] = *(const f32x4*)(part + (size_t)(row0 + ai * HALF + m * 16) * 4);
+#pragma unroll
+    for (int ai = 0; ai < 2; ++ai)
+#pragma unroll
+        for (int m = 0; m < 4; ++m) rs[ai][m] = rsqrtf(sum4(t[ai][m]) * invn + 1e-6f);
+}
 struct EpiMlpIn { static constexpr bool PERM = true, AFTER_DRAIN = false; static constexpr int MIDK = 0;
     const float* ssqx; bf16_t* H;
     __device__ __forceinline__ void operator()(const f32x4 (&acc)[2][2][4][2], const Unit& u, int wr, int wc, int fr, int fq) const {
         const int row0 = u.pm * BM + wr * 64 + fr, col0 = u.pn * BM + wc * 32 + 8 * fq;
+        float rs[2][4]; rstd8(rs, ssqx, row0, 1.f / 1024.f);
 #pragma unroll
         for (int ai = 0; ai < 2; ++ai)
 #pragma unroll
-            for (int m = 0; m < 4; ++m) { const int row = row0 + ai * HALF + m * 16; const float rs = rstd16(ssqx + (size_t)row * 16, 1.f / 1024.f);
-                bf16_t* rowp = H + (size_t)row * 4096 + col0;
-#pragma unroll
-                for (int bj = 0; bj < 2; ++bj) { f32x4 v0 = acc[ai][bj][m][0] * rs, v1 = acc[ai][bj][m][1] * rs;
+            for (int m = 0; m < 4; ++m) { bf16_t* rowp = H + (size_t)(row0 + ai * HALF + m * 16) * 4096 + col0;
+#pragma unroll
+                for (int bj = 0; bj < 2; ++bj) { f32x4 v0 = acc[ai][bj][m][0] * rs[ai][m], v1 = acc[ai][bj][m][1] * rs[ai][m];
 #pragma unroll
                     for (int i = 0; i < 4; ++i) { const float a = fmaxf(v0[i], 0.f), b = fmaxf(v1[i], 0.f); v0[i] = a * a; v1[i] = b * b; }
-                    *(u32x4*)(rowp + bj * HALF) = pack8(v0, v1); } asm volatile("" ::: "memory"); }
+                    *(u32x4*)(rowp + bj * HALF) = pack8(v0, v1); } }
     }
 };
 template <int MIDK_> struct EpiRes { static constexpr bool PERM = true, AFTER_DRAIN = false; static constexpr int MIDK = MIDK_;
-    const float* xold; float* xnew; bf16_t* XB; float* ssqx; const float* ssqa;
+    const float* xold; float* xnew; bf16_t* XB; float* ssqx; const float* ssqa; PG8_LAS float* xch;
     __device__ __forceinline__ void midk(f32x4 (&acc)[2][2][4][2], const Unit& u, int wr, int fr) const {
 #pragma unroll
         for (int ai = 0; ai < 2; ++ai)
 #pragma unroll
-            for (int m = 0; m < 4; ++m) { const int row = u.pm * BM + ai * HALF + wr * 64 + m * 16 + fr; const f32x4 a = *(const f32x4*)(ssqa + (size_t)row * 8), b = *(const f32x4*)(ssqa + (size_t)row * 8 + 4);
-                const float rs = rsqrtf((sum4(a) + (b[0] + b[1])) * (1.f / 768.f) + 1e-6f);
-#pragma unroll
-                for (int bj = 0; bj < 2; ++bj)
-#pragma unroll
-                    for (int n = 0; n < 2; ++n) acc[ai][bj][m][n] *= rs; asm volatile("" ::: "memory"); }
+            for (int mp = 0; mp < 2; ++mp) { f32x4 a[2], b[2];
+#pragma unroll
+                for (int k = 0; k < 2; ++k) { const float* q = ssqa + (size_t)(u.pm * BM + ai * HALF + wr * 64 + (2 * mp + k) * 16 + fr) * 8; a[k] = *(const f32x4*)q; b[k] = *(const f32x4*)(q + 4); }
+#pragma unroll
+                for (int k = 0; k < 2; ++k) { const float rs = rsqrtf((sum4(a[k]) + (b[k][0] + b[k][1])) * (1.f / 768.f) + 1e-6f);
+#pragma unroll
+                    for (int bj = 0; bj < 2; ++bj)
+#pragma unroll
+                        for (int n = 0; n < 2; ++n) acc[ai][bj][2 * mp + k][n] *= rs; }
+                asm volatile("" ::: "memory"); }
     }
     __device__ __forceinline__ void operator()(const f32x4 (&acc)[2][2][4][2], const Unit& u, int wr, int wc, int fr, int fq) const {
         const int row0 = u.pm * BM + wr * 64 + fr, col0 = u.pn * BM + wc * 32 + 8 * fq;
-#pragma unroll
-        for (int ai = 0; ai < 2; ++ai)
-#pragma unroll
-            for (int m = 0; m < 4; ++m) { const int row = row0 + ai * HALF + m * 16; float s = 0.f;
-#pragma unroll
-                for (int bj = 0; bj < 2; ++bj) { const size_t off = (size_t)row * 1024 + col0 + bj * HALF;
-                    const f32x4 o0 = *(const f32x4*)(xold + off) + acc[ai][bj][m][0], o1 = *(const f32x4*)(xold + off + 4) + acc[ai][bj][m][1];
+        PG8_LAS float* xw = xch + (wr * 64 + fr) * 4 + wc; asm volatile("" : "+v"(xw));
+#pragma unroll
+        for (int ai = 0; ai < 2; ++ai) { f32x4 pre[4][2][2];
+#pragma unroll
+            for (int m = 0; m < 4; ++m)
+#pragma unroll
+                for (int bj = 0; bj < 2; ++bj) { const float* q = xold + (size_t)(row0 + ai * HALF + m * 16) * 1024 + col0 + bj * HALF; pre[m][bj][0] = *(const f32x4*)q; pre[m][bj][1] = *(const f32x4*)(q + 4); }
+#pragma unroll
+            for (int m = 0; m < 4; ++m) { float s = 0.f;
+#pragma unroll
+                for (int bj = 0; bj < 2; ++bj) { const size_t off = (size_t)(row0 + ai * HALF + m * 16) * 1024 + col0 + bj * HALF;
+                    const f32x4 o0 = pre[m][bj][0] + acc[ai][bj][m][0], o1 = pre[m][bj][1] + acc[ai][bj][m][1];
                     *(f32x4*)(xnew + off) = o0; *(f32x4*)(xnew + off + 4) = o1; *(u32x4*)(XB + off) = pack8(o0, o1); s += ssq4(o0) + ssq4(o1); }
-                s = fq_sum(s); if (fq == 0) ssqx[(size_t)row * 16 + u.pn * 4 + wc] = s; asm volatile("" ::: "memory"); }
+                s = fq_sum(s); if (fq == 0) xw[(ai * HALF + m * 16) * 4] = s; }
+            asm volatile("" ::: "memory"); }
+        PG8_EPI_BAR();
+        const int t = (wr * 4 + wc) * 64 + fq * 16 + fr;
+        if (t < 256) { const f32x4 pz = *(const PG8_LAS f32x4*)(xch + t * 4); ssqx[(size_t)(u.pm * BM + t) * 4 + u.pn] = sum4(pz); }
     }
 };
 struct EpiIn { static constexpr bool PERM = true, AFTER_DRAIN = false; static constexpr int MIDK = 0;
-    const float* ssqx; bf16_t *UT, *CQ, *CKV, *KPE; float *ssqcq, *ssqckv, *ssqpe;
+    const float* ssqx; bf16_t *UT, *CQ, *CKV, *KPER; float *ssqcq, *ssqckv, *ssqpe; const float *gk, *rope;
     __device__ __forceinline__ void operator()(const f32x4 (&acc)[2][2][4][2], const Unit& u, int wr, int wc, int fr, int fq) const {
         const int row0 = u.pm * BM + wr * 64 + fr, c0 = wc * 32 + 8 * fq, pn = u.pn;
+        float rs8[2][4]; rstd8(rs8, ssqx, row0, 1.f / 1024.f);
 #pragma unroll
         for (int ai = 0; ai < 2; ++ai)
 #pragma unroll
-            for (int m = 0; m < 4; ++m) { const int row = row0 + ai * HALF + m * 16; const float rs = rstd16(ssqx + (size_t)row * 16, 1.f / 1024.f);
+            for (int m = 0; m < 4; ++m) { const int row = row0 + ai * HALF + m * 16; const float rs = rs8[ai][m];
                 if (pn == 0) { const int b = row >> 11, s = row & 2047; bf16_t* base = UT + ((size_t)(b * 256 + c0)) * 2048 + s;
 #pragma unroll
                     for (int bj = 0; bj < 2; ++bj)
@@ -280,8 +308,13 @@
 #pragma unroll
                     for (int bj = 0; bj < 2; ++bj) { const f32x4 v0 = acc[ai][bj][m][0] * rs, v1 = acc[ai][bj][m][1] * rs; *(u32x4*)(dst + bj * HALF) = pack8(v0, v1); s += ssq4(v0) + ssq4(v1); }
                     s = fq_sum(s); if (fq == 0) (pn == 1 ? ssqcq : ssqckv)[(size_t)row * 4 + wc] = s;
-                } else if (wc < 2) { const f32x4 v0 = acc[ai][0][m][0] * rs, v1 = acc[ai][0][m][1] * rs; *(u32x4*)(KPE + (size_t)row * 64 + c0) = pack8(v0, v1);
-                    float s = fq_sum(ssq4(v0) + ssq4(v1)); if (fq == 0) ssqpe[(size_t)row * 2 + wc] = s; } asm volatile("" ::: "memory"); }
+                } else if (wc < 2) { const int j = 16 * wc + 4 * fq; const f32x4 v0 = acc[ai][0][m][0] * rs, v1 = acc[ai][0][m][1] * rs;
+                    const f32x4 x1 = v0 * *(const f32x4*)(gk + 128 + j), x2 = v1 * *(const f32x4*)(gk + 160 + j);
+                    const f32x4 cs = *(const f32x4*)(rope + (size_t)row * 64 + j), sn = *(const f32x4*)(rope + (size_t)row * 64 + 32 + j);
+                    const f32x4 o1 = x1 * cs - x2 * sn, o2 = x2 * cs + x1 * sn;
+                    *(u32x2*)(KPER + (size_t)row * 64 + j) = (u32x2){cvt_pk_bf16(o1[0], o1[1]), cvt_pk_bf16(o1[2], o1[3])};
+                    *(u32x2*)(KPER + (size_t)row * 64 + 32 + j) = (u32x2){cvt_pk_bf16(o2[0], o2[1]), cvt_pk_bf16(o2[2], o2[3])};
+                    float s = fq_sum(ssq4(v0) + ssq4(v1)); if (fq == 0) ssqpe[(size_t)row * 2 + wc] = s; } }
     }
 };
 struct EpiDft { static constexpr bool PERM = true, AFTER_DRAIN = false; static constexpr int MIDK = 0;
@@ -293,80 +326,73 @@
 #pragma unroll
             for (int m = 0; m < 4; ++m) { bf16_t* rowp = PQ + ((size_t)(b * 2048 + sp0 + ai * HALF + m * 16)) * 512 + pq * 256 + wc * 32 + 8 * fq;
 #pragma unroll
-                for (int bj = 0; bj < 2; ++bj) *(u32x4*)(rowp + bj * HALF) = pack8(acc[ai][bj][m][0], acc[ai][bj][m][1]); asm volatile("" ::: "memory"); }
+                for (int bj = 0; bj < 2; ++bj) *(u32x4*)(rowp + bj * HALF) = pack8(acc[ai][bj][m][0], acc[ai][bj][m][1]); }
     }
 };
 struct EpiQ { static constexpr bool PERM = true, AFTER_DRAIN = false; static constexpr int MIDK = 0;
     const float* ssqcq; bf16_t* Q;
     __device__ __forceinline__ void operator()(const f32x4 (&acc)[2][2][4][2], const Unit& u, int wr, int wc, int fr, int fq) const {
         const int row0 = u.pm * BM + wr * 64 + fr, col0 = u.pn * BM + wc * 32 + 8 * fq;
+        float rs[2][4]; rstd8(rs, ssqcq, row0, 1.f / 256.f);
 #pragma unroll
         for (int ai = 0; ai < 2; ++ai)
 #pragma unroll
-            for (int m = 0; m < 4; ++m) { const int row = row0 + ai * HALF + m * 16; const float rs = rstd4(ssqcq + (size_t)row * 4, 1.f / 256.f);
-                bf16_t* rowp = Q + (size_t)row * 1152 + col0;
-#pragma unroll
-                for (int bj = 0; bj < 2; ++bj) if (col0 + bj * HALF < 1152) *(u32x4*)(rowp + bj * HALF) = pack8(acc[ai][bj][m][0] * rs, acc[ai][bj][m][1] * rs); asm volatile("" ::: "memory"); }
-    }
-};
-}
-
-namespace pg8 {
-typedef float f32x2 __attribute__((ext_vector_type(2)));
-#define PG8_EPI_BAR() do { asm volatile("s_waitcnt lgkmcnt(0)" ::: "memory"); __builtin_amdgcn_s_barrier(); asm volatile("" ::: "memory"); } while (0)
+            for (int m = 0; m < 4; ++m) { bf16_t* rowp = Q + (size_t)(row0 + ai * HALF + m * 16) * 1152 + col0;
+#pragma unroll
+                for (int bj = 0; bj < 2; ++bj) if (col0 + bj * HALF < 1152) *(u32x4*)(rowp + bj * HALF) = pack8(acc[ai][bj][m][0] * rs[ai][m], acc[ai][bj][m][1] * rs[ai][m]); }
+    }
+};
 struct EpiKV { static constexpr bool PERM = true, AFTER_DRAIN = false; static constexpr int MIDK = 0;
-    const float *ssqckv, *ssqpe, *gk, *rope; const bf16_t* KPE; bf16_t *K, *V; PG8_LAS float* xch;
+    const float *ssqckv, *ssqpe, *gk; const bf16_t* KPER; bf16_t *K, *V; PG8_LAS float* xch;
     __device__ __forceinline__ void operator()(const f32x4 (&acc)[2][2][4][2], const Unit& u, int wr, int wc, int fr, int fq) const {
-        const int h = u.pn, row0 = u.pm * BM + wr * 64 + fr, c0 = wc * 32 + 8 * fq;
-        float rck[2][4];
+        const int h = u.pn, row0 = u.pm * BM + wr * 64 + fr, c0 = wc * 32 + 8 * fq, j4 = 4 * (4 * wc + fq);
+        float rck[2][4]; rstd8(rck, ssqckv, row0, 1.f / 256.f);
+        PG8_LAS float* xw = xch + (wr * 64 + fr) * 4 + wc; asm volatile("" : "+v"(xw));
+        f32x2 pe2[2][4]; u32x2 kp[2][4];
 #pragma unroll
         for (int ai = 0; ai < 2; ++ai)
 #pragma unroll
-            for (int m = 0; m < 4; ++m) { const int row = row0 + ai * HALF + m * 16; const float rc = rstd4(ssqckv + (size_t)row * 4, 1.f / 256.f); rck[ai][m] = rc;
-                const f32x4 v0 = acc[ai][0][m][0] * rc, v1 = acc[ai][0][m][1] * rc; const float s = fq_sum(ssq4(v0) + ssq4(v1));
-                if (fq == 0) xch[(ai * HALF + wr * 64 + m * 16 + fr) * 4 + wc] = s; }
+            for (int m = 0; m < 4; ++m) { const int row = row0 + ai * HALF + m * 16; pe2[ai][m] = *(const f32x2*)(ssqpe + (size_t)row * 2); kp[ai][m] = *(const u32x2*)(KPER + (size_t)row * 64 + j4);
+                const f32x4 v0 = acc[ai][0][m][0] * rck[ai][m], v1 = acc[ai][0][m][1] * rck[ai][m]; const float s = fq_sum(ssq4(v0) + ssq4(v1));
+                if (fq == 0) xw[(ai * HALF + m * 16) * 4] = s; }
+        const f32x4 g0 = *(const f32x4*)(gk + c0), g1 = *(const f32x4*)(gk + c0 + 4);
         PG8_EPI_BAR();
-        const f32x4 g0 = *(const f32x4*)(gk + c0), g1 = *(const f32x4*)(gk + c0 + 4);
-        const int i0 = 2 * (4 * wc + fq);
-        const f32x2 gp1 = *(const f32x2*)(gk + 128 + i0), gp2 = *(const f32x2*)(gk + 160 + i0);
+        const PG8_LAS float* xr = xw - wc;
 #pragma unroll
         for (int ai = 0; ai < 2; ++ai)
 #pragma unroll
-            for (int m = 0; m < 4; ++m) { const int row = row0 + ai * HALF + m * 16, rowt = ai * HALF + wr * 64 + m * 16 + fr;
-                const f32x4 part = *(const PG8_LAS f32x4*)(xch + rowt * 4); const f32x2 pe2 = *(const f32x2*)(ssqpe + (size_t)row * 2);
-                const float rc = rck[ai][m], rk = rsqrtf((sum4(part) + (pe2[0] + pe2[1])) * (1.f / 192.f) + 1e-6f), rr = rc * rk;
+            for (int m = 0; m < 4; ++m) { const int row = row0 + ai * HALF + m * 16;
+                const f32x4 part = *(const PG8_LAS f32x4*)(xr + (ai * HALF + m * 16) * 4);
+                const float rc = rck[ai][m], rk = rsqrtf((sum4(part) + (pe2[ai][m][0] + pe2[ai][m][1])) * (1.f / 192.f) + 1e-6f), rr = rc * rk;
                 *(u32x4*)(K + (size_t)row * 1152 + h * 192 + c0) = pack8(acc[ai][0][m][0] * rr * g0, acc[ai][0][m][1] * rr * g1);
                 *(u32x4*)(V + (size_t)row * 768 + h * 128 + c0) = pack8(acc[ai][1][m][0] * rc, acc[ai][1][m][1] * rc);
-                const unsigned a = *(const unsigned*)(KPE + (size_t)row * 64 + i0), b = *(const unsigned*)(KPE + (size_t)row * 64 + 32 + i0);
-                const f32x2 cs = *(const f32x2*)(rope + (size_t)row * 64 + i0), sn = *(const f32x2*)(rope + (size_t)row * 64 + 32 + i0);
-                const float x1a = __builtin_bit_cast(float, a << 16) * rk * gp1[0], x1b = __builtin_bit_cast(float, a & 0xffff0000u) * rk * gp1[1];
-                const float x2a = __builtin_bit_cast(float, b << 16) * rk * gp2[0], x2b = __builtin_bit_cast(float, b & 0xffff0000u) * rk * gp2[1];
-                *(unsigned*)(K + (size_t)row * 1152 + h * 192 + 128 + i0) = cvt_pk_bf16(x1a * cs[0] - x2a * sn[0], x1b * cs[1] - x2b * sn[1]);
-                *(unsigned*)(K + (size_t)row * 1152 + h * 192 + 160 + i0) = cvt_pk_bf16(x2a * cs[0] + x1a * sn[0], x2b * cs[1] + x1b * sn[1]);
-                asm volatile("" ::: "memory"); }
+                const unsigned a = kp[ai][m][0], b = kp[ai][m][1];
+                *(u32x2*)(K + (size_t)row * 1152 + h * 192 + 128 + j4) = (u32x2){cvt_pk_bf16(__builtin_bit_cast(float, a << 16) * rk, __builtin_bit_cast(float, a & 0xffff0000u) * rk),
+                                                                               cvt_pk_bf16(__builtin_bit_cast(float, b << 16) * rk, __builtin_bit_cast(float, b & 0xffff0000u) * rk)}; }
     }
 };
 struct EpiY { static constexpr bool PERM = true, AFTER_DRAIN = false; static constexpr int MIDK = 0;
     bf16_t* MIX; PG8_LAS float* xch;
     __device__ __forceinline__ void operator()(const f32x4 (&acc)[2][2][4][2], const Unit& u, int wr, int wc, int fr, int fq) const {
         const int row0 = u.pm * BM + wr * 64 + fr, c0 = wc * 32 + 8 * fq;
+        PG8_LAS float* xw = xch + (wr * 64 + fr) * 4 + wc; asm volatile("" : "+v"(xw));
 #pragma unroll
         for (int ai = 0; ai < 2; ++ai)
 #pragma unroll
             for (int m = 0; m < 4; ++m) { float s = 0.f;
 #pragma unroll
                 for (int bj = 0; bj < 2; ++bj) s += ssq4(acc[ai][bj][m][0]) + ssq4(acc[ai][bj][m][1]);
-                s = fq_sum(s); if (fq == 0) xch[(ai * HALF + wr * 64 + m * 16 + fr) * 4 + wc] = s; }
+                s = fq_sum(s); if (fq == 0) xw[(ai * HALF + m * 16) * 4] = s; }
         PG8_EPI_BAR();
+        const PG8_LAS float* xr = xw - wc;
 #pragma unroll
         for (int ai = 0; ai < 2; ++ai)
 #pragma unroll
-            for (int m = 0; m < 4; ++m) { const int row = row0 + ai * HALF + m * 16, rowt = ai * HALF + wr * 64 + m * 16 + fr;
-                const f32x4 part = *(const PG8_LAS f32x4*)(xch + rowt * 4); const float rf = rsqrtf(sum4(part) * (1.f / 256.f) + 1e-6f);
+            for (int m = 0; m < 4; ++m) { const int row = row0 + ai * HALF + m * 16;
+                const f32x4 part = *(const PG8_LAS f32x4*)(xr + (ai * HALF + m * 16) * 4); const float rf = rsqrtf(sum4(part) * (1.f / 256.f) + 1e-6f);
                 bf16_t* rowp = MIX + (size_t)row * 1024 + 768 + c0;
 #pragma unroll
-                for (int bj = 0; bj < 2; ++bj) *(u32x4*)(rowp + bj * HALF) = pack8(acc[ai][bj][m][0] * rf, acc[ai][bj][m][1] * rf);
-                asm volatile("" ::: "memory"); }
+                for (int bj = 0; bj < 2; ++bj) *(u32x4*)(rowp + bj * HALF) = pack8(acc[ai][bj][m][0] * rf, acc[ai][bj][m][1] * rf); }
     }
 };
 }
@@ -558,13 +584,14 @@
 constexpr int NWAVES = 8, MK_THREADS = NWAVES * 64;
 constexpr int MK_LDS = 147456, XCH_OFF = 131072, MISC_OFF = XCH_OFF + 4096, CW_BAR = 4096, CTL_ZERO_BYTES = 65536;
 
-__device__ __forceinline__ void tr_item(const float* W, int K, int N, int koff, const float* g1, const float* g2, int ksplit, bf16_t* WT, LAS float* scr, int item, int lane) {
+__device__ __forceinline__ void tr_item(const float* W, int K, int N, int koff, const float* g1, const float* g2, int ksplit, bf16_t* WT, LAS float* scr, int item, int lane, int perm_from = 1 << 30) {
     const int nblk = N / 32, kb = item / nblk, nb = item % nblk, k0 = 64 * kb, n0 = 32 * nb;
 #pragma unroll 8
     for (int i = 0; i < 32; ++i) {
         const int kk = 2 * i + (lane >> 5), kp = k0 + kk, ks = (kp + koff) & (K - 1);
         const float g = g1 ? (kp < ksplit ? g1[kp] : g2[kp - ksplit]) : 1.f;
-        scr[kk * 33 + (lane & 31)] = W[(size_t)ks * N + n0 + (lane & 31)] * g;
+        int nc = n0 + (lane & 31); if (nc >= perm_from) { const int c = nc - perm_from; nc = perm_from + ((c >> 2) & 1) * 32 + 16 * (c >> 5) + 4 * ((c >> 3) & 3) + (c & 3); }
+        scr[kk * 33 + (lane & 31)] = W[(size_t)ks * N + nc] * g;
     }
     asm volatile("s_waitcnt lgkmcnt(0)" ::: "memory");
     const int c = lane & 7;
@@ -590,7 +617,7 @@
         constexpr int I_IN = 16 * 26, I_QU = 4 * 36, I_KV = 4 * 48, I_OUT = 16 * 32, I_MI = 16 * 128, I_MO = 64 * 32, I_L = I_IN + I_QU + I_KV + I_OUT + I_MI + I_MO;
         for (int it = gw; it < DEPTH * I_L; it += NGW) {
             const int l = it / I_L; int r = it % I_L; unsigned char* wl = ws + WS_W + (size_t)l * LW;
-            if (r < I_IN) { tr_item(p.in[I_WIN] + (size_t)l * DM * INW, DM, INW, 0, p.in[I_ANG] + l * DM, nullptr, DM, (bf16_t*)(wl + OW_IN), scr, r, lane); continue; } r -= I_IN;
+            if (r < I_IN) { tr_item(p.in[I_WIN] + (size_t)l * DM * INW, DM, INW, 0, p.in[I_ANG] + l * DM, nullptr, DM, (bf16_t*)(wl + OW_IN), scr, r, lane, 768); continue; } r -= I_IN;
             if (r < I_QU) { tr_item(p.in[I_WQUP] + (size_t)l * QL * QUPW, QL, QUPW, 0, p.in[I_QAG] + l * QL, nullptr, QL, (bf16_t*)(wl + OW_QUP), scr, r, lane); continue; } r -= I_QU;
             if (r < I_KV) { tr_item(p.in[I_WKVUP] + (size_t)l * KVL * KVUPW, KVL, KVUPW, 0, p.in[I_KVAG] + l * KVL, nullptr, KVL, (bf16_t*)(wl + OW_KVUP), scr, r, lane); continue; } r -= I_KV;
             if (r < I_OUT) { tr_item(p.in[I_WOUT] + (size_t)l * DM * DM, DM, DM, FW, p.in[I_AOG] + l * AW, p.in[I_FOG] + l * FW, AW, (bf16_t*)(wl + OW_OUT), scr, r, lane); continue; } r -= I_OUT;
@@ -640,7 +667,7 @@
             u32x2* o8 = (u32x2*)(XB + (size_t)m * DM) + lane;
 #pragma unroll
             for (int j = 0; j < 4; ++j) o8[64 * j] = (u32x2){pk2(v[j].x, v[j].y), pk2(v[j].z, v[j].w)};
-            if (lane < 16) SSQ[(size_t)m * 16 + lane] = lane == 0 ? s : 0.f;
+            if (lane < 4) SSQ[(size_t)m * 4 + lane] = lane == 0 ? s : 0.f;
         }
     }
     {
@@ -723,6 +750,10 @@
 }
 
 constexpr int N_PHASES = 1 + 6 * DEPTH;
+#ifndef DUP_PH
+#define DUP_PH -1
+#define DUP_SUB 7
+#endif
 #ifndef PHM
 #define PHM 0xffff
 #endif
@@ -741,37 +772,38 @@
         if (p.ph_hi > 1) xcd_barrier(bar);
     }
     for (int ph = p.ph_lo < 1 ? 1 : p.ph_lo; ph < p.ph_hi; ++ph) {
+        for (int rep = 0; rep < ((ph == DUP_PH) ? 2 : 1); ++rep) {
+            const int sub = rep == 0 ? p.sub : DUP_SUB; if (rep) __syncthreads();
         int tid = threadIdx.x; asm volatile("" : "+v"(tid));
         unsigned char* ws; { unsigned long long w_ = (unsigned long long)p.ws; asm volatile("" : "+s"(w_)); ws = (unsigned char*)(__attribute__((address_space(1))) unsigned char*)w_; }
-        {
             const int l = (ph - 1) / 6, s = (ph - 1) % 6;
             unsigned char* wl = ws + WS_W + (size_t)l * LW;
             pg8::StaticOrder S;
             if (s == 0 && ((PHM & 1) != 0)) {
                 pg8::Gemm g{BP(WS_XB), (const bf16_t*)(wl + OW_IN), T, INWP, DM}; S.init(T, INWP, G, bid);
-                pg8::EpiIn E{FP(WS_SSQX), BP(WS_UT), BP(WS_CQ), BP(WS_CKV), BP(WS_KPE), FP(WS_SSQCQ), FP(WS_SSQCKV), FP(WS_SSQPE)};
+                pg8::EpiIn E{FP(WS_SSQX), BP(WS_UT), BP(WS_CQ), BP(WS_CKV), BP(WS_KPE), FP(WS_SSQCQ), FP(WS_SSQCKV), FP(WS_SSQPE), p.in[I_KNG] + l * QKD, FP(WS_ROPE)};
                 pg8::gemm_phase<pg8::EpiIn, pg8::StaticOrder, true, true>(lds, g, S, E, tid);
             } else if (s == 1 && ((PHM & 2) != 0)) {
-                if ((p.sub & 1) && ((PHM & 64) != 0)) { pg8::Gemm g{BP(WS_F), BP(WS_UT), 4096, 4096, 2048}; S.init(4096, 4096, G, bid); pg8::EpiDft E{BP(WS_PQ)};
+                if ((sub & 1) && ((PHM & 64) != 0)) { pg8::Gemm g{BP(WS_F), BP(WS_UT), 4096, 4096, 2048}; S.init(4096, 4096, G, bid); pg8::EpiDft E{BP(WS_PQ)};
                     pg8::gemm_phase<pg8::EpiDft, pg8::StaticOrder, true, true>(lds, g, S, E, tid); }
-                if ((p.sub & 2) && ((PHM & 128) != 0)) { pg8::Gemm g{BP(WS_CQ), (const bf16_t*)(wl + OW_QUP), T, QUPWP, QL}; S.init(T, QUPWP, G, bid); pg8::EpiQ E{FP(WS_SSQCQ), BP(WS_Q)};
+                if ((sub & 2) && ((PHM & 128) != 0)) { pg8::Gemm g{BP(WS_CQ), (const bf16_t*)(wl + OW_QUP), T, QUPWP, QL}; S.init(T, QUPWP, G, bid); pg8::EpiQ E{FP(WS_SSQCQ), BP(WS_Q)};
                     pg8::gemm_phase<pg8::EpiQ, pg8::StaticOrder, true, true>(lds, g, S, E, tid); }
-                if ((p.sub & 4) && ((PHM & 512) != 0)) { pg8::Gemm g{BP(WS_CKV), (const bf16_t*)(wl + OW_KVUP), T, KVUPW, KVL}; S.init(T, KVUPW, G, bid);
-                    pg8::EpiKV E{FP(WS_SSQCKV), FP(WS_SSQPE), p.in[I_KNG] + l * QKD, FP(WS_ROPE), BP(WS_KPE), BP(WS_K), BP(WS_V), (LAS float*)(lds + XCH_OFF)};
+                if ((sub & 4) && ((PHM & 512) != 0)) { pg8::Gemm g{BP(WS_CKV), (const bf16_t*)(wl + OW_KVUP), T, KVUPW, KVL}; S.init(T, KVUPW, G, bid);
+                    pg8::EpiKV E{FP(WS_SSQCKV), FP(WS_SSQPE), p.in[I_KNG] + l * QKD, BP(WS_KPE), BP(WS_K), BP(WS_V), (LAS float*)(lds + XCH_OFF)};
                     pg8::gemm_phase<pg8::EpiKV, pg8::StaticOrder, true, true>(lds, g, S, E, tid); }
             } else if (s == 2 && ((PHM & 4) != 0)) {
-                if ((p.sub & 1) && ((PHM & 1024) != 0)) {
+                if ((sub & 1) && ((PHM & 1024) != 0)) {
                     const int vcu = (G % 8 == 0) ? (bid % 8) * (G / 8) + bid / 8 : bid;
                     for (int ui = vcu; ui < BATCH * NH * 8; ui += G) { const int bh = ui >> 3, qb = ui & 7, b = bh / NH, h = bh - b * NH; const size_t row0 = (size_t)b * SEQ + qb * 256;
                         att::attn_unit(BP(WS_Q) + row0 * QUPW + h * QKD, BP(WS_K) + (size_t)b * SEQ * QUPW + h * QKD, BP(WS_V) + (size_t)b * SEQ * AW + h * VD, BP(WS_MIX) + row0 * 1024 + h * VD,
                                        FP(WS_SSQA) + row0 * 8 + h, p.in[I_QNG] + l * QKD, FP(WS_ROPE) + row0 * 64, (LAS char*)lds, tid); }
                 }
-                if ((p.sub & 2) && ((PHM & 2048) != 0)) { pg8::Gemm g{BP(WS_PQ), (const bf16_t*)(wl + OW_Y), T, 256, 512}; S.init(T, 256, G, bid);
+                if ((sub & 2) && ((PHM & 2048) != 0)) { pg8::Gemm g{BP(WS_PQ), (const bf16_t*)(wl + OW_Y), T, 256, 512}; S.init(T, 256, G, bid);
                     pg8::EpiY E{BP(WS_MIX), (LAS float*)(lds + XCH_OFF)};
                     pg8::gemm_phase<pg8::EpiY, pg8::StaticOrder, true, true>(lds, g, S, E, tid); }
             } else if (s == 3 && ((PHM & 8) != 0)) {
                 pg8::Gemm g{BP(WS_MIX), (const bf16_t*)(wl + OW_OUT), T, DM, DM}; S.init(T, DM, G, bid);
-                pg8::EpiRes<12> E{l == 0 ? p.x : p.out, p.out, BP(WS_XB), FP(WS_SSQX), FP(WS_SSQA)};
+                pg8::EpiRes<12> E{l == 0 ? p.x : p.out, p.out, BP(WS_XB), FP(WS_SSQX), FP(WS_SSQA), (LAS float*)(lds + XCH_OFF)};
                 pg8::gemm_phase<pg8::EpiRes<12>, pg8::StaticOrder, true, true>(lds, g, S, E, tid);
             } else if (s == 4 && ((PHM & 16) != 0)) {
                 pg8::Gemm g{BP(WS_XB), (const bf16_t*)(wl + OW_MI), T, FF, DM}; S.init(T, FF, G, bid);
@@ -779,7 +811,7 @@
                 pg8::gemm_phase<pg8::EpiMlpIn, pg8::StaticOrder, true, true>(lds, g, S, E, tid);
             } else if ((PHM & 32) != 0) {
                 pg8::Gemm g{BP(WS_H), (const bf16_t*)(wl + OW_MO), T, DM, FF}; S.init(T, DM, G, bid);
-                pg8::EpiRes<0> E{p.out, p.out, BP(WS_XB), FP(WS_SSQX), nullptr};
+                pg8::EpiRes<0> E{p.out, p.out, BP(WS_XB), FP(WS_SSQX), nullptr, (LAS float*)(lds + XCH_OFF)};
                 pg8::gemm_phase<pg8::EpiRes<0>, pg8::StaticOrder, true, true>(lds, g, S, E, tid);
             }
         }
```

New measurement: 2.474 ms. -5.6%, faster.
